# Performance work log

Measured on AMD Instinct MI355X. Metric: run time of the kernel, lower is better.

Reference implementation:

```python
"""Hybrid decoder trunk: 4 post-norm (DeepNorm) layers. Each layer is a macaron
half-step SwiGLU FFN, then one token mixer chosen by layer index mod 3
(0: native sparse attention, 1: HGRN2 gated linear recurrence, 2: sliding-window
GQA with attention sinks), then a second half-step SwiGLU FFN. Every mixer is causal.
Input x: (BATCH, SEQ, D_MODEL) float32. Output: (BATCH, SEQ, D_MODEL).
"""
import math
import jax, jax.numpy as jnp
from jax import lax
import numpy as np

D_MODEL = 1024
BATCH = 8
SEQ = 4096
DEPTH = 4

N_MIXERS = 3
REL_BUCKETS = 32
REL_EXACT = REL_BUCKETS // 2
REL_MAX_DIST = 128
ATTN_HEADS = 16
HEAD_DIM = D_MODEL // ATTN_HEADS
NSA_KV_HEADS = 4
NSA_QPG = ATTN_HEADS // NSA_KV_HEADS
CMP_STRIDE = 16
CMP_LEN = 2 * CMP_STRIDE
CMP_HIDDEN = 2 * HEAD_DIM
SEL_BLOCK = 64
SEL_COUNT = 16
NSA_WINDOW = 512
NSA_QBLOCK = 64
NSA_IN = ATTN_HEADS * HEAD_DIM + 6 * NSA_KV_HEADS * HEAD_DIM + 3 * ATTN_HEADS
HGRN_HEADS = 8
HGRN_KDIM = D_MODEL // HGRN_HEADS
HGRN_VDIM = D_MODEL // HGRN_HEADS
HGRN_CHUNK = 64
SWA_KV_HEADS = 2
SWA_QPG = ATTN_HEADS // SWA_KV_HEADS
SWA_WINDOW = 128
SWA_BLOCK = SWA_WINDOW
SWA_IN = ATTN_HEADS * HEAD_DIM + 2 * SWA_KV_HEADS * HEAD_DIM
D_FF = 2816
LN_EPS = 1e-5
RMS_EPS = 1e-6
NEG_INF = -1e30
N_NSA = len(range(0, DEPTH, N_MIXERS))
N_HGRN = len(range(1, DEPTH, N_MIXERS))
N_SWA = len(range(2, DEPTH, N_MIXERS))


F32 = jnp.float32


def _layer_norm(x, g, b):
    xf = x.astype(F32)
    mu = jnp.mean(xf, axis=-1, keepdims=True)
    xc = xf - mu
    var = jnp.mean(xc * xc, axis=-1, keepdims=True)
    return (xc * lax.rsqrt(var + LN_EPS) * g.astype(F32) + b.astype(F32)).astype(x.dtype)


def _swiglu(x, w_gate, w_up, w_down):
    return (jax.nn.silu(x @ w_gate) * (x @ w_up)) @ w_down


def _t5_bucket(dist):
    n = jnp.maximum(dist, 0)
    nf = jnp.maximum(n, 1).astype(F32)
    large = REL_EXACT + (jnp.log(nf / REL_EXACT) / math.log(REL_MAX_DIST / REL_EXACT)
                         * (REL_BUCKETS - REL_EXACT)).astype(jnp.int32)
    return jnp.where(n < REL_EXACT, n, jnp.minimum(large, REL_BUCKETS - 1))


def _rel_bias(table, dist):
    return jnp.moveaxis(table[_t5_bucket(dist)], -1, 0).astype(F32)


def _masked_softmax(logits, valid):
    p = jax.nn.softmax(jnp.where(valid, logits.astype(F32), NEG_INF), axis=-1)
    return jnp.where(valid, p, 0.0)


def _lower_bounds(lb_param):
    sm = jax.nn.softmax(lb_param.astype(F32), axis=0)
    return jnp.cumsum(sm, axis=0) - sm[0]


def _nsa(x, w_in, w_out, cmp_pos, cmp_w1, cmp_w2, rel_bias):
    B, T, _ = x.shape
    dt = x.dtype
    G, Q, Dh = NSA_KV_HEADS, NSA_QPG, HEAD_DIM
    n_cmp = T // CMP_STRIDE - 1
    n_blk = T // SEL_BLOCK
    n_sel = min(SEL_COUNT, n_blk)
    n_qb = T // NSA_QBLOCK
    scale = Dh ** -0.5
    kvw = G * Dh
    h = x @ w_in
    sizes = [ATTN_HEADS * Dh] + [kvw] * 6
    q, k_c, v_c, k_s, v_s, k_w, v_w, gate = jnp.split(h, np.cumsum(sizes).tolist(), axis=-1)

    def heads(z):
        return z.reshape(B, T, G, Dh)

    def compress(z, pos, w1, w2):
        ch = heads(z).reshape(B, T // CMP_STRIDE, CMP_STRIDE, G, Dh)
        blk = jnp.concatenate([ch[:, :-1], ch[:, 1:]], axis=2) + pos[:, None, :]
        hid = jax.nn.gelu(jnp.einsum('bnlgd,lde->bnge', blk, w1))
        return jnp.einsum('bnge,ed->bgnd', hid, w2)

    kc = compress(k_c, cmp_pos[0], cmp_w1[0], cmp_w2[0])
    vc = compress(v_c, cmp_pos[1], cmp_w1[1], cmp_w2[1])
    cmp_end = CMP_STRIDE * jnp.arange(n_cmp, dtype=jnp.int32) + CMP_LEN - 1
    ci = np.arange(n_cmp)[:, None]
    bj = np.arange(n_blk)[None, :]
    overlap = jnp.asarray(((CMP_STRIDE * ci < SEL_BLOCK * (bj + 1)) &
                           (CMP_STRIDE * ci + CMP_LEN > SEL_BLOCK * bj)).astype(np.float32))

    def sel_blocks(z):
        return heads(z).reshape(B, n_blk, SEL_BLOCK, G, Dh).transpose(0, 3, 1, 2, 4)

    ks, vs = sel_blocks(k_s), sel_blocks(v_s)

    def win_keys(z):
        return jnp.pad(heads(z).transpose(0, 2, 1, 3), ((0, 0), (0, 0), (NSA_WINDOW, 0), (0, 0)))

    kw, vw = win_keys(k_w), win_keys(v_w)
    q_blocks = q.reshape(B, n_qb, NSA_QBLOCK, G, Q, Dh).transpose(1, 0, 3, 4, 2, 5)
    g_blocks = jax.nn.sigmoid(gate.astype(F32)).reshape(B, n_qb, NSA_QBLOCK, G, Q, 3).transpose(1, 0, 3, 4, 2, 5)
    bi = jnp.arange(B)[:, None, None, None]
    gi = jnp.arange(G)[None, :, None, None]
    tab_g = rel_bias.reshape(REL_BUCKETS, G, Q).transpose(1, 0, 2)
    blk_ids = jnp.arange(n_blk, dtype=jnp.int32)
    tok_in_blk = jnp.arange(SEL_BLOCK, dtype=jnp.int32)
    win_off = jnp.arange(NSA_WINDOW + NSA_QBLOCK, dtype=jnp.int32)

    def block(args):
        qb, gb, qi = args
        t = qi * NSA_QBLOCK + jnp.arange(NSA_QBLOCK, dtype=jnp.int32)
        d_c = t[:, None] - cmp_end[None, :]
        l_c = (jnp.einsum('bgqtd,bgnd->bgqtn', qb, kc).astype(F32) * scale
               + _rel_bias(rel_bias, d_c).reshape(G, Q, NSA_QBLOCK, n_cmp))
        p_c = _masked_softmax(l_c, d_c >= 0)
        o_c = jnp.einsum('bgqtn,bgnd->bgqtd', p_c.astype(dt), vc)
        imp = jnp.einsum('bgqtn,nj->bgtj', p_c, overlap)
        cur = (t // SEL_BLOCK)[:, None]
        forced = (blk_ids == 0) | (blk_ids == cur) | (blk_ids == cur - 1)
        imp = jnp.where(blk_ids > cur, -1e9, jnp.where(forced, 1e9, imp))
        _, idx = lax.top_k(imp, n_sel)
        k_g = ks[bi, gi, idx].reshape(B, G, NSA_QBLOCK, n_sel * SEL_BLOCK, Dh)
        v_g = vs[bi, gi, idx].reshape(B, G, NSA_QBLOCK, n_sel * SEL_BLOCK, Dh)
        pos = (idx[..., None] * SEL_BLOCK + tok_in_blk).reshape(B, G, NSA_QBLOCK, n_sel * SEL_BLOCK)
        d_s = t[:, None] - pos
        b_s = tab_g[gi, _t5_bucket(d_s)].transpose(0, 1, 4, 2, 3).astype(F32)
        l_s = jnp.einsum('bgqtd,bgtsd->bgqts', qb, k_g).astype(F32) * scale + b_s
        p_s = _masked_softmax(l_s, (d_s >= 0)[:, :, None])
        o_s = jnp.einsum('bgqts,bgtsd->bgqtd', p_s.astype(dt), v_g)
        start = qi * NSA_QBLOCK
        k_wb = lax.dynamic_slice_in_dim(kw, start, NSA_WINDOW + NSA_QBLOCK, axis=2)
        v_wb = lax.dynamic_slice_in_dim(vw, start, NSA_WINDOW + NSA_QBLOCK, axis=2)
        s_abs = start - NSA_WINDOW + win_off
        d_w = t[:, None] - s_abs[None, :]
        valid_w = (d_w >= 0) & (d_w < NSA_WINDOW) & (s_abs >= 0)[None, :]
        l_w = (jnp.einsum('bgqtd,bgsd->bgqts', qb, k_wb).astype(F32) * scale
               + _rel_bias(rel_bias, d_w).reshape(G, Q, NSA_QBLOCK, NSA_WINDOW + NSA_QBLOCK))
        p_w = _masked_softmax(l_w, valid_w)
        o_w = jnp.einsum('bgqts,bgsd->bgqtd', p_w.astype(dt), v_wb)
        return (gb[..., 0:1] * o_c + gb[..., 1:2] * o_s + gb[..., 2:3] * o_w).astype(dt)

    o = lax.map(block, (q_blocks, g_blocks, jnp.arange(n_qb, dtype=jnp.int32)))
    o = o.transpose(1, 0, 4, 2, 3, 5).reshape(B, T, D_MODEL)
    return o @ w_out


def _hgrn2(x, w_in, w_out, norm_gain, lb):
    B, T, _ = x.shape
    H, K, V, C = HGRN_HEADS, HGRN_KDIM, HGRN_VDIM, HGRN_CHUNK
    n_ch = T // C
    h = (x @ w_in).astype(F32)
    zq, zf, zi, zg = jnp.split(h, 4, axis=-1)
    lbf = lb.astype(F32)
    q = jax.nn.silu(zq)
    log_f = jnp.logaddexp(jnp.log(lbf), jnp.log1p(-lbf) + jax.nn.log_sigmoid(zf))
    k = (1.0 - lbf) * jax.nn.sigmoid(-zf)

    def chunks(z, d):
        return z.reshape(B, n_ch, C, H, d).transpose(1, 0, 3, 2, 4)

    causal = jnp.tril(jnp.ones((C, C), dtype=bool))[None, None, :, :, None]

    def step(S, inp):
        qc, kc, vc, gc = inp
        bcum = jnp.cumsum(gc, axis=2)
        o_inter = jnp.einsum('bhck,bhkv->bhcv', qc * jnp.exp(bcum), S)
        diff = jnp.where(causal, bcum[:, :, :, None, :] - bcum[:, :, None, :, :], -jnp.inf)
        a = jnp.einsum('bhtk,bhsk,bhtsk->bhts', qc, kc, jnp.exp(diff))
        o_intra = jnp.einsum('bhts,bhsv->bhtv', a, vc)
        b_last = bcum[:, :, -1]
        S_new = (jnp.exp(b_last)[..., None] * S
                 + jnp.einsum('bhsk,bhsv->bhkv', kc * jnp.exp(b_last[:, :, None] - bcum), vc))
        return S_new, o_inter + o_intra

    S0 = jnp.zeros((B, H, K, V), F32)
    _, o = lax.scan(step, S0, (chunks(q, K), chunks(k, K), chunks(zi, V), chunks(log_f, K)))
    o = o.transpose(1, 0, 3, 2, 4).reshape(B, T, H, V)
    o = o * lax.rsqrt(jnp.mean(o * o, axis=-1, keepdims=True) + RMS_EPS) * norm_gain.astype(F32)
    o = o * jax.nn.silu(zg.reshape(B, T, H, V))
    return o.reshape(B, T, D_MODEL).astype(x.dtype) @ w_out


def _swa(x, w_in, w_out, sinks, rel_bias):
    B, T, _ = x.shape
    nb = T // SWA_BLOCK
    Kv, Q, Dh, L = SWA_KV_HEADS, SWA_QPG, HEAD_DIM, SWA_BLOCK
    scale = Dh ** -0.5
    h = x @ w_in
    q, k, v = jnp.split(h, [ATTN_HEADS * Dh, ATTN_HEADS * Dh + Kv * Dh], axis=-1)
    q = q.reshape(B, nb, L, Kv, Q, Dh)

    def band(z):
        z = jnp.pad(z.reshape(B, T, Kv, Dh), ((0, 0), (L, 0), (0, 0), (0, 0))).reshape(B, nb + 1, L, Kv, Dh)
        return jnp.concatenate([z[:, :-1], z[:, 1:]], axis=2)

    kb, vb = band(k), band(v)
    tl = jnp.arange(L, dtype=jnp.int32)
    sl = jnp.arange(2 * L, dtype=jnp.int32)
    dist = tl[:, None] + L - sl[None, :]
    bias = _rel_bias(rel_bias, dist).reshape(Kv, Q, L, 2 * L)
    abs_s = jnp.arange(nb, dtype=jnp.int32)[:, None] * L - L + sl[None, :]
    valid = ((dist >= 0) & (dist < SWA_WINDOW))[None] & (abs_s >= 0)[:, None, :]
    logits = jnp.einsum('bntgqd,bnsgd->bngqts', q, kb).astype(F32) * scale + bias
    logits = jnp.where(valid[None, :, None, None], logits, NEG_INF)
    sink = sinks.astype(F32).reshape(Kv, Q)[None, None, :, :, None, None]
    m = jnp.maximum(jnp.max(logits, axis=-1, keepdims=True), sink)
    e = jnp.exp(logits - m)
    p = e / (jnp.sum(e, axis=-1, keepdims=True) + jnp.exp(sink - m))
    o = jnp.einsum('bngqts,bnsgd->bntgqd', p.astype(x.dtype), vb).reshape(B, T, D_MODEL)
    return o @ w_out


def setup_inputs(seed: int = 0) -> dict:
    key = jax.random.key(seed)
    ks = jax.random.split(key, 22)
    beta = (8.0 * DEPTH) ** -0.25
    D = D_MODEL

    def nrm(k, shape, scale):
        return jax.random.normal(k, shape, F32) * scale

    return {
        'x': nrm(ks[0], (BATCH, SEQ, D), 1.0),
        'rel_bias': nrm(ks[1], (REL_BUCKETS, ATTN_HEADS), 0.5),
        'ln_gain': 1.0 + nrm(ks[2], (DEPTH, 3, D), 0.02),
        'ln_bias': nrm(ks[3], (DEPTH, 3, D), 0.02),
        'ffn1_w_gate': nrm(ks[4], (DEPTH, D, D_FF), D ** -0.5),
        'ffn1_w_up': nrm(ks[5], (DEPTH, D, D_FF), D ** -0.5),
        'ffn1_w_down': nrm(ks[6], (DEPTH, D_FF, D), beta * D_FF ** -0.5),
        'ffn2_w_gate': nrm(ks[7], (DEPTH, D, D_FF), D ** -0.5),
        'ffn2_w_up': nrm(ks[8], (DEPTH, D, D_FF), D ** -0.5),
        'ffn2_w_down': nrm(ks[9], (DEPTH, D_FF, D), beta * D_FF ** -0.5),
        'nsa_w_in': nrm(ks[10], (N_NSA, D, NSA_IN), D ** -0.5),
        'nsa_w_out': nrm(ks[11], (N_NSA, D, D), beta * D ** -0.5),
        'nsa_cmp_pos': nrm(ks[12], (N_NSA, 2, CMP_LEN, HEAD_DIM), 0.1),
        'nsa_cmp_w1': nrm(ks[13], (N_NSA, 2, CMP_LEN, HEAD_DIM, CMP_HIDDEN), (CMP_LEN * HEAD_DIM) ** -0.5),
        'nsa_cmp_w2': nrm(ks[14], (N_NSA, 2, CMP_HIDDEN, HEAD_DIM), CMP_HIDDEN ** -0.5),
        'hgrn_w_in': nrm(ks[15], (N_HGRN, D, 4 * D), D ** -0.5),
        'hgrn_w_out': nrm(ks[16], (N_HGRN, D, D), beta * D ** -0.5),
        'hgrn_norm_gain': 1.0 + nrm(ks[17], (N_HGRN, HGRN_VDIM), 0.02),
        'hgrn_lb': nrm(ks[18], (DEPTH, D), 1.0),
        'swa_w_in': nrm(ks[19], (N_SWA, D, SWA_IN), D ** -0.5),
        'swa_w_out': nrm(ks[20], (N_SWA, D, D), beta * D ** -0.5),
        'swa_sinks': nrm(ks[21], (N_SWA, ATTN_HEADS), 0.5),
    }


def reference(x, rel_bias, ln_gain, ln_bias, ffn1_w_gate, ffn1_w_up, ffn1_w_down,
              ffn2_w_gate, ffn2_w_up, ffn2_w_down, nsa_w_in, nsa_w_out, nsa_cmp_pos,
              nsa_cmp_w1, nsa_cmp_w2, hgrn_w_in, hgrn_w_out, hgrn_norm_gain, hgrn_lb,
              swa_w_in, swa_w_out, swa_sinks):
    alpha = (2.0 * DEPTH) ** 0.25
    lbs = _lower_bounds(hgrn_lb)
    for i in range(DEPTH):
        x = _layer_norm(alpha * x + 0.5 * _swiglu(x, ffn1_w_gate[i], ffn1_w_up[i], ffn1_w_down[i]),
                        ln_gain[i, 0], ln_bias[i, 0])
        kind, slot = i % N_MIXERS, i // N_MIXERS
        if kind == 0:
            y = _nsa(x, nsa_w_in[slot], nsa_w_out[slot], nsa_cmp_pos[slot], nsa_cmp_w1[slot],
                     nsa_cmp_w2[slot], rel_bias)
        elif kind == 1:
            y = _hgrn2(x, hgrn_w_in[slot], hgrn_w_out[slot], hgrn_norm_gain[slot], lbs[i])
        else:
            y = _swa(x, swa_w_in[slot], swa_w_out[slot], swa_sinks[slot], rel_bias)
        x = _layer_norm(alpha * x + y, ln_gain[i, 1], ln_bias[i, 1])
        x = _layer_norm(alpha * x + 0.5 * _swiglu(x, ffn2_w_gate[i], ffn2_w_up[i], ffn2_w_down[i]),
                        ln_gain[i, 2], ln_bias[i, 2])
    return x
```

## Files before the change

kernel.hip:

```cpp
#include <hip/hip_runtime.h>
#include <hip/hip_cooperative_groups.h>
#include <cstdio>
namespace cg = cooperative_groups;

typedef unsigned short bf16_t;
typedef short bf16x8 __attribute__((ext_vector_type(8)));
typedef short s16x4 __attribute__((ext_vector_type(4)));
typedef float f32x4 __attribute__((ext_vector_type(4)));
typedef float f32x16 __attribute__((ext_vector_type(16)));
typedef unsigned u32x2 __attribute__((ext_vector_type(2)));
typedef unsigned u32x4 __attribute__((ext_vector_type(4)));
#define LAS __attribute__((address_space(3)))
#define DI __device__ __forceinline__

constexpr int MTOK = 32768, DM = 1024, DFF = 2816, SEQ = 4096, NB = 8;
constexpr float ALPHA = 1.681792830507429f;
constexpr size_t MiB = 1ull << 20;
constexpr size_t W_GU1 = 0, W_D1 = 11534336, W_GU2 = 17301504, W_D2 = 28835840, W_IN = 34603008, W_OUT = 42991616,
                 W_W1T = 45088768, W_W2T = 46137344, W_C = 46170112;
constexpr size_t C_GU1 = W_C, C_GU2 = C_GU1 + 2 * 5632 * 4, C_IN = C_GU2 + 2 * 5632 * 4, C_POSB = C_IN + 2 * 4096 * 4,
                 C_LBV = C_POSB + 2 * 256 * 4, C_BTAB = C_LBV + 1024 * 4, C_END = C_BTAB + 16 * 132 * 4;
constexpr size_t WS_TB = 48 * MiB, WS_BIG = 112 * MiB, WS_O = 432 * MiB, WS_MISC = 496 * MiB;
constexpr size_t WS_STATS = WS_MISC, WS_SUMSQ = WS_STATS + 3 * MiB, WS_KC = WS_SUMSQ + 1 * MiB, WS_VC = WS_KC + 1 * MiB, WS_BAR = WS_VC + 1 * MiB, WS_END = WS_BAR + 16384;
static_assert(C_END <= 48 * MiB, "weights region");
constexpr int LDS_BYTES = 144 * 1024;

struct P {
  const float *x, *rel_bias, *ln_gain, *ln_bias, *f1g, *f1u, *f1d, *f2g, *f2u, *f2d, *nsa_win, *nsa_wout, *nsa_pos, *nsa_w1, *nsa_w2,
      *hg_win, *hg_wout, *hg_gain, *hg_lb, *swa_win, *swa_wout, *swa_sinks;
  float* out; unsigned char* ws;
};

DI unsigned pk2(float a, float b) { typedef __bf16 bf2 __attribute__((ext_vector_type(2))); bf2 v; v[0] = (__bf16)a; v[1] = (__bf16)b; return __builtin_bit_cast(unsigned, v); }
DI bf16_t f2bf(float a) { return __builtin_bit_cast(unsigned short, (__bf16)a); }
DI float bf2f(bf16_t v) { return __uint_as_float(((unsigned)v) << 16); }
DI int lane_id_() { int l; asm volatile("v_mbcnt_lo_u32_b32 %0, -1, 0\n\tv_mbcnt_hi_u32_b32 %0, -1, %0" : "=v"(l)); return l; }
DI float sigmoidf_(float v) { return 1.0f / (1.0f + __expf(-v)); }


#define XB_TMO      128
#define XB_XCNT(j)  (256  + 64 * (j))
#define XB_XSUB(j)  (1280 + 64 * (j))
#define XB_XGEN(j)  (2304 + 64 * (j))
#define XB_TOP      3328
#define XB_TOPGEN   3392
#define XCD_BAR_WORDS 3456
#define XB_SPIN_CAP (1u << 20)
DI unsigned xb_ld(unsigned* p)              { return __hip_atomic_load(p, __ATOMIC_RELAXED, __HIP_MEMORY_SCOPE_AGENT); }
DI unsigned xb_add(unsigned* p, unsigned v) { return __hip_atomic_fetch_add(p, v, __ATOMIC_RELAXED, __HIP_MEMORY_SCOPE_AGENT); }
DI unsigned xb_xcc_id() { return (unsigned)__builtin_amdgcn_s_getreg((3 << 11) | 20) & 0xFu; }
#define XB_SPIN(cond, bar) do { unsigned _sp = 0; while (cond) { __builtin_amdgcn_s_sleep(1); \
    if ((++_sp & 255u) == 0u) { if (xb_ld(&(bar)[XB_TMO])) break; if (_sp > XB_SPIN_CAP) { atomicAdd(&(bar)[XB_TMO], 1u); break; } } } } while (0)
struct XcdBarrier { unsigned* bar; unsigned x; volatile LAS unsigned* st; };
DI XcdBarrier xcd_barrier_post(int wv, unsigned* bar, volatile LAS unsigned* st) {
  XcdBarrier b; b.bar = bar; b.x = xb_xcc_id(); b.st = st;
  if (wv == 0 && lane_id_() == 0) (void)xb_add(&bar[XB_XCNT(b.x)], 1u);
  return b;
}
DI void xcd_barrier_complete(unsigned* bar, unsigned x, unsigned& nloc, unsigned& nx) {
  const unsigned G = gridDim.x * gridDim.y * gridDim.z;
  unsigned sum, cnt, mine, sp = 0u;
  for (;;) {
    sum = 0u; cnt = 0u; mine = 0u;
#pragma unroll 1
    for (unsigned j = 0; j < 16; ++j) { const unsigned c = xb_ld(&bar[XB_XCNT(j)]); sum += c; cnt += (c > 0u) ? 1u : 0u; mine = (j == x) ? c : mine; }
    if (sum == G) break;
    __builtin_amdgcn_s_sleep(1);
    if ((++sp & 255u) == 0u) { if (xb_ld(&bar[XB_TMO])) break; if (sp > XB_SPIN_CAP) { atomicAdd(&bar[XB_TMO], 1u); break; } }
  }
  nloc = mine > 0u ? mine : 1u; nx = cnt > 0u ? cnt : 1u;
}
DI void xcd_barrier(int wv, const XcdBarrier& b) {
  asm volatile("s_waitcnt vmcnt(0)" ::: "memory");
  __syncthreads();
  if (wv == 0 && lane_id_() == 0) {
    unsigned* bar = b.bar;
    __builtin_amdgcn_s_waitcnt(0);
    unsigned nloc = b.st[0], nx = b.st[1];
    if (nloc == 0u) { xcd_barrier_complete(bar, b.x, nloc, nx); b.st[0] = nloc; b.st[1] = nx; }
    const unsigned old = xb_add(&bar[XB_XSUB(b.x)], 1u);
    const unsigned gen = old / nloc;
    if (old + 1u == (gen + 1u) * nloc) {
      __builtin_amdgcn_fence(__ATOMIC_RELEASE, "agent");
      asm volatile("s_waitcnt vmcnt(0)" ::: "memory");
      const unsigned og = xb_add(&bar[XB_TOP], 1u);
      const unsigned tg = og / nx;
      if (og + 1u == (tg + 1u) * nx) xb_add(&bar[XB_TOPGEN], 1u);
      else XB_SPIN(xb_ld(&bar[XB_TOPGEN]) == tg, bar);
      __builtin_amdgcn_fence(__ATOMIC_ACQUIRE, "agent");
      xb_add(&bar[XB_XGEN(b.x)], 1u);
      asm volatile("s_waitcnt vmcnt(0)" ::: "memory");
    } else {
      XB_SPIN(xb_ld(&bar[XB_XGEN(b.x)]) == gen, bar);
      __builtin_amdgcn_fence(__ATOMIC_ACQUIRE, "agent");
      asm volatile("s_waitcnt vmcnt(0)" ::: "memory");
    }
  }
  __syncthreads();
}

namespace pg8 {
constexpr int BM = 256, BK = 64, HALF = 128, HTB = HALF * BK * 2, STAGE_BYTES = 8 * HTB, NXCD = 8, WGM = 8;
DI int lds_byte(int r, int c) { const int st = (r >> 4) * 2 + (c >> 5), rr = r & 15, cc = c & 31, ob = rr * 64 + cc * 2; return st * 1024 + (ob ^ (((ob >> 9) & 1) << 5)); }
DI void stage_rc(int b, int& R, int& C) { const int st = b / 1024, sb = b % 1024, swz = sb ^ (((sb >> 9) & 1) << 5); R = (st >> 1) * 16 + swz / 64; C = (st & 1) * 32 + (swz % 64) / 2; }
struct Unit { int pm, pn; };
struct Gemm { const bf16_t* A; const bf16_t* Bt; int M, N, K; };
struct StaticOrder {
  int nM, nN, nwg, G, c;
  DI void init(int M, int N, int G_, int c_) { nM = M / BM; nN = N / BM; nwg = nM * nN; G = G_; c = c_; }
  DI bool next(int i, Unit& u) const {
    const long L = (long)i * G + c; if (L >= nwg) return false;
    int wgid = (int)L; { const int q = nwg / NXCD, r = nwg % NXCD, xcd = wgid % NXCD, off = wgid / NXCD; wgid = (xcd < r ? xcd * (q + 1) : r * (q + 1) + (xcd - r) * q) + off; }
    const int nig = WGM * nN, gid = wgid / nig, fm = gid * WGM, gsz = (nM - fm) < WGM ? (nM - fm) : WGM;
    u.pm = fm + ((wgid % nig) % gsz); u.pn = (wgid % nig) / gsz; return true;
  }
};
template <class Epi>
DI void gemm_phase(int wv, LAS unsigned char* lds, const Gemm g, const StaticOrder& S, const Epi& E) {
  int tid_ = wv * 64 + lane_id_(); asm volatile("" : "+v"(tid_)); const int tid = tid_, wid = __builtin_amdgcn_readfirstlane(tid >> 6), lane = tid & 63, wr = wid >> 2, wc = wid & 3, fr = lane & 15, fq = lane >> 4;
  const int K = g.K, nt = K / BK;
  unsigned voffA[2];
#pragma unroll
  for (int i = 0; i < 2; ++i) { int R, C; stage_rc(tid * 16 + i * 8192, R, C); voffA[i] = (unsigned)(R * K + C) * 2u; }
  const size_t kstep = (size_t)(BK * 2), hstep = (size_t)HALF * K * 2, tstep = 2 * hstep;
  const unsigned ldsw = (unsigned)wid * 1024u;
  const int aoff = lds_byte(wr * 64 + fr, fq * 8), boff = lds_byte(wc * 32 + fr, fq * 8);
#define PG8_SA(b, h) (((b) * 2 + (h)) * HTB)
#define PG8_SB(b, h) ((4 + (b) * 2 + (h)) * HTB)
#define PG8_STAGE(bufoff, gbase, voff) do { _Pragma("unroll") for (int _i = 0; _i < 2; ++_i) \
    __builtin_amdgcn_global_load_lds((const unsigned*)((const char*)(gbase) + (voff)[_i]), (LAS unsigned*)(lds + (bufoff) + ldsw + _i * 8192), 16, 0, 0); } while (0)
#define PG8_LDA(dst, b, h) do { _Pragma("unroll") for (int m = 0; m < 4; ++m) _Pragma("unroll") for (int k = 0; k < 2; ++k) dst[m][k] = *(const LAS bf16x8*)(lds + PG8_SA(b, h) + aoff + m * 2048 + k * 1024); } while (0)
#define PG8_LDB(dst, b, h) do { _Pragma("unroll") for (int n = 0; n < 2; ++n) _Pragma("unroll") for (int k = 0; k < 2; ++k) dst[n][k] = *(const LAS bf16x8*)(lds + PG8_SB(b, h) + boff + n * 2048 + k * 1024); } while (0)
#define PG8_MMA(ai, bj, At, Bt) do { __builtin_amdgcn_s_setprio(1); _Pragma("unroll") for (int m = 0; m < 4; ++m) _Pragma("unroll") for (int n = 0; n < 2; ++n) _Pragma("unroll") for (int k = 0; k < 2; ++k) \
    acc[ai][bj][m][n] = __builtin_amdgcn_mfma_f32_16x16x32_bf16(Bt[n][k], At[m][k], acc[ai][bj][m][n], 0, 0, 0); __builtin_amdgcn_s_setprio(0); } while (0)
#define PG8_WAIT_V(n) asm volatile("s_waitcnt vmcnt(" #n ")" ::: "memory")
#define PG8_WAIT_L(n) asm volatile("s_waitcnt lgkmcnt(" #n ")" ::: "memory")
#define PG8_BAR __builtin_amdgcn_s_barrier()
#define PG8_SCHED __builtin_amdgcn_sched_barrier(0)
  Unit cur, nxt; int ui = 0;
  if (!S.next(0, cur)) return;
  f32x4 acc[2][2][4][2];
#pragma unroll
  for (int a = 0; a < 2; ++a)
#pragma unroll
    for (int b = 0; b < 2; ++b)
#pragma unroll
      for (int m = 0; m < 4; ++m)
#pragma unroll
        for (int n = 0; n < 2; ++n) acc[a][b][m][n] = (f32x4){0.f, 0.f, 0.f, 0.f};
  bf16x8 At[4][2], B0[2][2], B1[2][2];
  const char* cA = (const char*)g.A + (size_t)cur.pm * tstep; const char* cB = (const char*)g.Bt + (size_t)cur.pn * tstep;
  PG8_STAGE(PG8_SB(0, 0), cB, voffA); PG8_STAGE(PG8_SA(0, 0), cA, voffA); PG8_STAGE(PG8_SB(0, 1), cB + hstep, voffA); PG8_STAGE(PG8_SA(0, 1), cA + hstep, voffA);
  if (wr == 1) PG8_BAR;
  PG8_WAIT_V(4); PG8_BAR;
  PG8_STAGE(PG8_SB(1, 0), cB + kstep, voffA); PG8_STAGE(PG8_SA(1, 0), cA + kstep, voffA); PG8_STAGE(PG8_SB(1, 1), cB + hstep + kstep, voffA);
  PG8_WAIT_V(6); PG8_BAR;
  for (;;) {
    const bool has_next = S.next(ui + 1, nxt);
    const char* nA = has_next ? (const char*)g.A + (size_t)nxt.pm * tstep : cA; const char* nB = has_next ? (const char*)g.Bt + (size_t)nxt.pn * tstep : cB;
    for (int t = 0; t < nt; t += 2) {
      const bool last = (t == nt - 2);
      const char* a1 = cA + (size_t)(t + 1) * kstep;
      const char* a2 = last ? nA : cA + (size_t)(t + 2) * kstep; const char* b2 = last ? nB : cB + (size_t)(t + 2) * kstep;
      const char* a3 = a2 + kstep; const char* b3 = b2 + kstep;
      PG8_LDB(B0, 0, 0); PG8_SCHED; PG8_LDA(At, 0, 0); PG8_STAGE(PG8_SA(1, 1), a1 + hstep, voffA);
      PG8_WAIT_L(8); PG8_BAR; PG8_WAIT_L(0); PG8_MMA(0, 0, At, B0); PG8_BAR; PG8_SCHED;
      PG8_LDB(B1, 0, 1); PG8_STAGE(PG8_SB(0, 0), b2, voffA);
      PG8_BAR; PG8_WAIT_L(0); PG8_MMA(0, 1, At, B1); PG8_BAR;
      PG8_LDA(At, 0, 1); PG8_STAGE(PG8_SA(0, 0), a2, voffA);
      PG8_BAR; PG8_WAIT_L(0); PG8_MMA(1, 0, At, B0); PG8_BAR; PG8_SCHED;
      PG8_STAGE(PG8_SB(0, 1), b2 + hstep, voffA);
      PG8_WAIT_V(6); PG8_BAR; PG8_MMA(1, 1, At, B1); PG8_BAR;
      PG8_LDB(B0, 1, 0); PG8_SCHED; PG8_LDA(At, 1, 0); PG8_STAGE(PG8_SA(0, 1), a2 + hstep, voffA);
      PG8_WAIT_L(8); PG8_BAR; PG8_WAIT_L(0); PG8_MMA(0, 0, At, B0); PG8_BAR; PG8_SCHED;
      PG8_LDB(B1, 1, 1); PG8_STAGE(PG8_SB(1, 0), b3, voffA);
      PG8_BAR; PG8_WAIT_L(0); PG8_MMA(0, 1, At, B1); PG8_BAR;
      PG8_LDA(At, 1, 1); PG8_STAGE(PG8_SA(1, 0), a3, voffA);
      PG8_BAR; PG8_WAIT_L(0); PG8_MMA(1, 0, At, B0); PG8_BAR; PG8_SCHED;
      PG8_STAGE(PG8_SB(1, 1), b3 + hstep, voffA);
      PG8_WAIT_V(6); PG8_BAR; PG8_MMA(1, 1, At, B1); PG8_BAR;
    }
    E(acc, cur, wr, wc, fr, fq);
    if (!has_next) break;
#pragma unroll
    for (int a = 0; a < 2; ++a)
#pragma unroll
      for (int b = 0; b < 2; ++b)
#pragma unroll
        for (int m = 0; m < 4; ++m)
#pragma unroll
          for (int n = 0; n < 2; ++n) acc[a][b][m][n] = (f32x4){0.f, 0.f, 0.f, 0.f};
    cur = nxt; cA = nA; cB = nB; ++ui;
  }
  PG8_WAIT_V(0);
  if (wr == 0) PG8_BAR;
  PG8_BAR;
}
}
DI void row_affine(const float* stats, int row, float& a, float& bb, float& mu, float& rstd) {
  if (stats) { const float s = stats[2 * row], ss = stats[2 * row + 1]; mu = s * (1.0f / 1024.0f); const float var = fmaxf(ss * (1.0f / 1024.0f) - mu * mu, 0.f); rstd = rsqrtf(var + 1e-5f); a = rstd; bb = -rstd * mu; }
  else { a = 1.f; bb = 0.f; mu = 0.f; rstd = 1.f; }
}
struct EpiUp {
  bf16_t* H; const float* stats; const float* c1; const float* c2;
  DI void operator()(const f32x4 (&acc)[2][2][4][2], const pg8::Unit& u, int wr, int wc, int fr, int fq) const {
    const int colg = u.pn * 256 + wc * 32 + 4 * fq, hcol = u.pn * 128 + wc * 32 + 4 * fq;
    f32x4 c1g[2], c2g[2], c1u[2], c2u[2];
#pragma unroll
    for (int n = 0; n < 2; ++n) { c1g[n] = *(const f32x4*)(c1 + colg + 16 * n); c2g[n] = *(const f32x4*)(c2 + colg + 16 * n); c1u[n] = *(const f32x4*)(c1 + colg + 128 + 16 * n); c2u[n] = *(const f32x4*)(c2 + colg + 128 + 16 * n); }
#pragma unroll
    for (int ai = 0; ai < 2; ++ai)
#pragma unroll
      for (int m = 0; m < 4; ++m) {
        const int row = u.pm * 256 + ai * 128 + wr * 64 + m * 16 + fr; float a, bb, mu, rstd; row_affine(stats, row, a, bb, mu, rstd);
#pragma unroll
        for (int n = 0; n < 2; ++n) {
          const f32x4 gv = acc[ai][0][m][n] * a + c1g[n] * bb + c2g[n], uv = acc[ai][1][m][n] * a + c1u[n] * bb + c2u[n];
          float h[4];
#pragma unroll
          for (int j = 0; j < 4; ++j) h[j] = gv[j] * sigmoidf_(gv[j]) * uv[j];
          u32x2 w; w.x = pk2(h[0], h[1]); w.y = pk2(h[2], h[3]);
          *(u32x2*)(H + (size_t)row * DFF + hcol + 16 * n) = w;
        }
        asm volatile("" ::: "memory");
      }
  }
};
struct EpiRes {
  float* T; const float* Tin; const float* stats_prev; const float* g; const float* b; float* stats_new; bf16_t* tb; float scale;
  DI void operator()(const f32x4 (&acc)[2][2][4][2], const pg8::Unit& u, int wr, int wc, int fr, int fq) const {
    const int col0 = u.pn * 256 + wc * 32 + 4 * fq;
    f32x4 gv[2][2], bv[2][2];
#pragma unroll
    for (int bj = 0; bj < 2; ++bj)
#pragma unroll
      for (int n = 0; n < 2; ++n) { gv[bj][n] = *(const f32x4*)(g + col0 + bj * 128 + 16 * n); bv[bj][n] = *(const f32x4*)(b + col0 + bj * 128 + 16 * n); }
#pragma unroll
    for (int ai = 0; ai < 2; ++ai)
#pragma unroll
      for (int m = 0; m < 4; ++m) {
        const int row = u.pm * 256 + ai * 128 + wr * 64 + m * 16 + fr; float a, bb, mu, rstd; row_affine(stats_prev, row, a, bb, mu, rstd);
        float rs = 0.f, rq = 0.f;
#pragma unroll
        for (int bj = 0; bj < 2; ++bj)
#pragma unroll
          for (int n = 0; n < 2; ++n) {
            const size_t off = (size_t)row * DM + col0 + bj * 128 + 16 * n;
            f32x4 tp = *(const f32x4*)(Tin + off);
            if (stats_prev) tp = (tp - mu) * rstd * gv[bj][n] + bv[bj][n];
            const f32x4 tn = tp * ALPHA + acc[ai][bj][m][n] * scale;
            *(f32x4*)(T + off) = tn;
            u32x2 w; w.x = pk2(tn[0], tn[1]); w.y = pk2(tn[2], tn[3]); *(u32x2*)(tb + off) = w;
            rs += tn[0] + tn[1] + tn[2] + tn[3]; rq += tn[0] * tn[0] + tn[1] * tn[1] + tn[2] * tn[2] + tn[3] * tn[3];
          }
        rs += __shfl_xor(rs, 16); rs += __shfl_xor(rs, 32); rq += __shfl_xor(rq, 16); rq += __shfl_xor(rq, 32);
        if (fq == 0) { atomicAdd(stats_new + 2 * row, rs); atomicAdd(stats_new + 2 * row + 1, rq); }
        asm volatile("" ::: "memory");
      }
  }
};
struct EpiIn {
  int mode; bf16_t* h; int ld; const float* stats; const float* c1; const float* c2; const float* lbv;
  bf16_t *hq, *hk, *hv, *hg; _Float16* hlf;
  template <int SECT>
  DI void body(const f32x4 (&acc)[2][2][4][2], const pg8::Unit& u, int wr, int wc, int fr, int fq) const {
    const int col0 = u.pn * 256 + wc * 32 + 4 * fq;
#pragma unroll
    for (int ai = 0; ai < 2; ++ai)
#pragma unroll
      for (int m = 0; m < 4; ++m) {
        const int row = u.pm * 256 + ai * 128 + wr * 64 + m * 16 + fr; float a, bb, mu, rstd; row_affine(stats, row, a, bb, mu, rstd);
#pragma unroll
        for (int bj = 0; bj < 2; ++bj)
#pragma unroll
          for (int n = 0; n < 2; ++n) {
            const int col = col0 + bj * 128 + 16 * n;
            const f32x4 v = acc[ai][bj][m][n] * a + (*(const f32x4*)(c1 + col)) * bb + *(const f32x4*)(c2 + col);
            if (SECT < 0) { u32x2 w; w.x = pk2(v[0], v[1]); w.y = pk2(v[2], v[3]); *(u32x2*)(h + (size_t)row * ld + col) = w; }
            else {
              const int cc = col & 1023; const size_t off = (size_t)row * 1024 + cc;
              if (SECT == 0 || SECT == 3) { u32x2 w; w.x = pk2(v[0] * sigmoidf_(v[0]), v[1] * sigmoidf_(v[1])); w.y = pk2(v[2] * sigmoidf_(v[2]), v[3] * sigmoidf_(v[3])); *(u32x2*)((SECT == 0 ? hq : hg) + off) = w; }
              else if (SECT == 1) {
                const f32x4 lb = *(const f32x4*)(lbv + cc); float kk[4]; typedef _Float16 h4 __attribute__((ext_vector_type(4))); h4 lf;
#pragma unroll
                for (int j = 0; j < 4; ++j) { kk[j] = (1.0f - lb[j]) / (1.0f + __expf(v[j])); lf[j] = (_Float16)__logf(1.0f - kk[j]); }
                u32x2 w; w.x = pk2(kk[0], kk[1]); w.y = pk2(kk[2], kk[3]); *(u32x2*)(hk + off) = w; *(h4*)(hlf + off) = lf;
              }
              else { u32x2 w; w.x = pk2(v[0], v[1]); w.y = pk2(v[2], v[3]); *(u32x2*)(hv + off) = w; }
            }
          }
        asm volatile("" ::: "memory");
      }
  }
  DI void operator()(const f32x4 (&acc)[2][2][4][2], const pg8::Unit& u, int wr, int wc, int fr, int fq) const {
    if (mode == 0) body<-1>(acc, u, wr, wc, fr, fq);
    else { const int sect = u.pn >> 2;
      if (sect == 0) body<0>(acc, u, wr, wc, fr, fq); else if (sect == 1) body<1>(acc, u, wr, wc, fr, fq); else if (sect == 2) body<2>(acc, u, wr, wc, fr, fq); else body<3>(acc, u, wr, wc, fr, fq); }
  }
};

DI void conv_strip(int wv, LAS unsigned char* lds, const float* src, int ldn, int K, int n0, int nvalid, bf16_t* dst, int dstrow0, const float* g, const float* b, float* c1, float* c2) {
  LAS bf16_t* tile = (LAS bf16_t*)lds;
  LAS float* red = (LAS float*)(lds + 64 * 72 * 2);
  int tid_ = wv * 64 + lane_id_(); asm volatile("" : "+v"(tid_)); const int tid = tid_, kr = tid >> 4, nc = (tid & 15) * 4;
  const bool colok = (n0 + nc) < nvalid;
  float s1[4] = {0.f, 0.f, 0.f, 0.f}, s2[4] = {0.f, 0.f, 0.f, 0.f};
  for (int k0 = 0; k0 < K; k0 += 64) {
    f32x4 w[2];
#pragma unroll
    for (int rr = 0; rr < 2; ++rr) { const int k = k0 + kr + rr * 32; w[rr] = colok ? *(const f32x4*)(src + (size_t)k * ldn + n0 + nc) : (f32x4){0.f, 0.f, 0.f, 0.f}; }
    __syncthreads();
#pragma unroll
    for (int rr = 0; rr < 2; ++rr) { const int k = k0 + kr + rr * 32; const float gk = g ? g[k] : 1.0f, bk = b ? b[k] : 0.0f;
#pragma unroll
      for (int j = 0; j < 4; ++j) { const bf16_t v = f2bf(w[rr][j] * gk); tile[(nc + j) * 72 + kr + rr * 32] = v; s1[j] += bf2f(v); s2[j] += bk * w[rr][j]; } }
    __syncthreads();
    { const int n = tid >> 3, kc = (tid & 7) * 8; *(u32x4*)(dst + (size_t)(dstrow0 + n) * K + k0 + kc) = *(const LAS u32x4*)(tile + n * 72 + kc); }
  }
  if (c1) {
    __syncthreads();
#pragma unroll
    for (int j = 0; j < 4; ++j) { red[kr * 64 + nc + j] = s1[j]; red[2048 + kr * 64 + nc + j] = s2[j]; }
    __syncthreads();
    if (tid < 128) { const int n = tid & 63, which = tid >> 6; float s = 0.f; for (int i = 0; i < 32; ++i) s += red[which * 2048 + i * 64 + n]; (which ? c2 : c1)[dstrow0 + n] = s; }
  }
  __syncthreads();
}

DI void convert_phase(int wv, const P& p, int L, LAS unsigned char* lds) {
  const int kind = L % 3, slot = L / 3;
  const int nin = kind == 0 ? 44 : (kind == 1 ? 64 : 20);
  const int njobs = 208 + nin + 16 + (kind == 0 ? 6 : 0);
  unsigned char* ws = p.ws;
  for (int j = blockIdx.x; j < njobs; j += gridDim.x) {
    if (j < 208) {
      const int f = j / 104, jj = j % 104;
      const float* lg = p.ln_gain + (size_t)(L * 3 + (f == 0 ? -1 : 1)) * DM; const float* lbias = p.ln_bias + (size_t)(L * 3 + (f == 0 ? -1 : 1)) * DM;
      const bool fold = !(L == 0 && f == 0);
      float* cbase = (float*)(ws + (f == 0 ? C_GU1 : C_GU2));
      if (jj < 88) {
        const int up = jj / 44, s = jj % 44, n0 = s * 64;
        const float* src = (f == 0 ? (up ? p.f1u : p.f1g) : (up ? p.f2u : p.f2g)) + (size_t)L * DM * DFF;
        conv_strip(wv, lds, src, DFF, DM, n0, DFF, (bf16_t*)(ws + (f == 0 ? W_GU1 : W_GU2)), (n0 >> 7) * 256 + (n0 & 127) + up * 128, fold ? lg : nullptr, fold ? lbias : nullptr, cbase, cbase + 5632);
      } else {
        const int s = jj - 88;
        const float* src = (f == 0 ? p.f1d : p.f2d) + (size_t)L * DFF * DM;
        conv_strip(wv, lds, src, DM, DFF, s * 64, DM, (bf16_t*)(ws + (f == 0 ? W_D1 : W_D2)), s * 64, nullptr, nullptr, nullptr, nullptr);
      }
    } else if (j < 208 + nin) {
      const int s = j - 208; const float* lg = p.ln_gain + (size_t)(L * 3) * DM; const float* lbias = p.ln_bias + (size_t)(L * 3) * DM;
      const float* src = kind == 0 ? p.nsa_win + (size_t)slot * DM * 2608 : (kind == 1 ? p.hg_win + (size_t)slot * DM * 4096 : p.swa_win + (size_t)slot * DM * 1280);
      const int ldn = kind == 0 ? 2608 : (kind == 1 ? 4096 : 1280);
      float* cbase = (float*)(ws + C_IN);
      conv_strip(wv, lds, src, ldn, DM, s * 64, ldn, (bf16_t*)(ws + W_IN), s * 64, lg, lbias, cbase, cbase + 4096);
    } else if (j < 208 + nin + 16) {
      const int s = j - 208 - nin;
      const float* src = kind == 0 ? p.nsa_wout + (size_t)slot * DM * DM : (kind == 1 ? p.hg_wout + (size_t)slot * DM * DM : p.swa_wout + (size_t)slot * DM * DM);
      conv_strip(wv, lds, src, DM, DM, s * 64, DM, (bf16_t*)(ws + W_OUT), s * 64, nullptr, nullptr, nullptr, nullptr);
    } else {
      const int s = j - 208 - nin - 16;
      if (s < 4) { const int kv = s >> 1, st = s & 1; float* pb = (float*)(ws + C_POSB) + kv * 256;
        conv_strip(wv, lds, p.nsa_w1 + ((size_t)slot * 2 + kv) * 2048 * 128, 128, 2048, st * 64, 128, (bf16_t*)(ws + W_W1T) + (size_t)kv * 128 * 2048, st * 64, nullptr, p.nsa_pos + ((size_t)slot * 2 + kv) * 2048, pb + 128, pb); }
      else { const int kv = s - 4; conv_strip(wv, lds, p.nsa_w2 + ((size_t)slot * 2 + kv) * 128 * 64, 64, 128, 0, 64, (bf16_t*)(ws + W_W2T) + (size_t)kv * 64 * 128, 0, nullptr, nullptr, nullptr, nullptr); }
    }
  }
}

DI void init_phase(int wv, const P& p) {
  int tid_ = wv * 64 + lane_id_(); asm volatile("" : "+v"(tid_)); const size_t gtid = (size_t)blockIdx.x * 512 + tid_, gsz = (size_t)gridDim.x * 512;
  for (size_t i = gtid; i < (4 * MiB) / 16; i += gsz) ((f32x4*)(p.ws + WS_STATS))[i] = (f32x4){0.f, 0.f, 0.f, 0.f};
  for (size_t i = gtid; i < (size_t)MTOK * DM / 4; i += gsz) { const f32x4 v = ((const f32x4*)p.x)[i]; u32x2 w; w.x = pk2(v[0], v[1]); w.y = pk2(v[2], v[3]); ((u32x2*)(p.ws + WS_TB))[i] = w; }
  if (gtid < 16 * 132) { const int hd = (int)gtid / 132, d = (int)gtid % 132; int bk;
    if (d < 16) bk = d; else { const float v = logf((float)d / 16.0f) / 2.0794415416798357f * 16.0f; bk = 16 + (int)v; if (bk > 31 || d >= 128) bk = 31; }
    ((float*)(p.ws + C_BTAB))[gtid] = p.rel_bias[bk * 16 + hd]; }
  if (gtid < 1024) { const float a0 = p.hg_lb[gtid], a1 = p.hg_lb[1024 + gtid], a2 = p.hg_lb[2048 + gtid], a3 = p.hg_lb[3072 + gtid];
    const float mx = fmaxf(fmaxf(a0, a1), fmaxf(a2, a3)); const float e0 = expf(a0 - mx), e1 = expf(a1 - mx), e2 = expf(a2 - mx), e3 = expf(a3 - mx);
    ((float*)(p.ws + C_LBV))[gtid] = e1 / (e0 + e1 + e2 + e3); }
}

DI void final_ln(int wv, const P& p, const float* stats, const float* g, const float* b) {
  int tid_ = wv * 64 + lane_id_(); asm volatile("" : "+v"(tid_)); const size_t gtid = (size_t)blockIdx.x * 512 + tid_, gsz = (size_t)gridDim.x * 512;
  for (size_t i = gtid; i < (size_t)MTOK * DM / 4; i += gsz) {
    const int row = (int)(i >> 8), c = (int)(i & 255) * 4; float a, bb, mu, rstd; row_affine(stats, row, a, bb, mu, rstd);
    const f32x4 v = ((const f32x4*)p.out)[i]; ((f32x4*)p.out)[i] = (v - mu) * rstd * (*(const f32x4*)(g + c)) + *(const f32x4*)(b + c);
  }
}
#define MFMA32(a, b, c) __builtin_amdgcn_mfma_f32_32x32x16_bf16((a), (b), (c), 0, 0, 0)
#define MFMA16(a, b, c) __builtin_amdgcn_mfma_f32_16x16x32_bf16((a), (b), (c), 0, 0, 0)
DI int crow(int reg, int h) { return (reg & 3) + 8 * (reg >> 2) + 4 * h; }
constexpr int KS_STRIDE = 72;

struct KVRegs { u32x4 k; bf16x8 v; };
DI void kv_load(KVRegs& r, const bf16_t* kg, const bf16_t* vg, size_t ldg, int tid) {
  asm volatile("" : "+v"(tid));
  const int key = tid >> 3, d8 = (tid & 7) * 8;
  r.k = *(const u32x4*)(kg + (size_t)key * ldg + d8); r.v = *(const bf16x8*)(vg + (size_t)key * ldg + d8);
}
DI void kv_store(const KVRegs& r, LAS bf16_t* Ks, LAS bf16_t* Vt, int vstride, int vcol0, int tid) {
  asm volatile("" : "+v"(tid));
  const int key = tid >> 3, d8 = (tid & 7) * 8;
  *(LAS u32x4*)(Ks + key * KS_STRIDE + d8) = r.k;
#pragma unroll
  for (int i = 0; i < 8; ++i) Vt[(d8 + i) * vstride + vcol0 + key] = (bf16_t)r.v[i];
}
DI void attn_scores(const LAS bf16_t* Ks, const bf16x8 (&qf)[4], int r, int h, f32x16 (&s)[2]) {
#pragma unroll
  for (int sub = 0; sub < 2; ++sub) {
    f32x16 a;
#pragma unroll
    for (int i = 0; i < 16; ++i) a[i] = 0.f;
#pragma unroll
    for (int ks = 0; ks < 4; ++ks) { const bf16x8 kf = *(const LAS bf16x8*)(Ks + (sub * 32 + r) * KS_STRIDE + ks * 16 + 8 * h); a = MFMA32(kf, qf[ks], a); }
    s[sub] = a;
  }
}
constexpr float QK_SCALE2 = 0.125f * 1.4426950408889634f;
DI void attn_logits(f32x16 (&s)[2], int t, int tw, int nt, int h, int base, int stride, int dmax, bool ok, const LAS float* btl) {
  const int dmin = tw - (base + 63 * stride), dmaxw = tw + nt - 1 - base;
  const bool far = dmin >= 128, interior = dmin >= 0 && dmaxw < dmax;
  const float bfar = btl[128];
  if (far && interior) {
#pragma unroll
    for (int sub = 0; sub < 2; ++sub)
#pragma unroll
      for (int reg = 0; reg < 16; ++reg) s[sub][reg] = ok ? s[sub][reg] * QK_SCALE2 + bfar : -1e30f;
  } else {
#pragma unroll
    for (int sub = 0; sub < 2; ++sub)
#pragma unroll
      for (int reg = 0; reg < 16; ++reg) {
        const int kk = sub * 32 + crow(reg, h); const int d = t - (base + kk * stride);
        const bool valid = (d >= 0) && (d < dmax) && ok;
        float bias; if (far) bias = bfar; else { const int di = d < 0 ? 0 : (d > 128 ? 128 : d); bias = btl[di]; }
        s[sub][reg] = valid ? s[sub][reg] * QK_SCALE2 + bias : -1e30f;
      }
  }
}
DI void attn_pv(const LAS bf16_t* Vt, int vstride, const f32x16 (&p)[2], f32x16 (&O)[2], int r, int h) {
#pragma unroll
  for (int sub = 0; sub < 2; ++sub)
#pragma unroll
    for (int s2 = 0; s2 < 2; ++s2) {
      u32x4 pp;
#pragma unroll
      for (int j = 0; j < 4; ++j) pp[j] = pk2(p[sub][8 * s2 + 2 * j], p[sub][8 * s2 + 2 * j + 1]);
      const bf16x8 pf = __builtin_bit_cast(bf16x8, pp);
#pragma unroll
      for (int dt = 0; dt < 2; ++dt) {
        const LAS bf16_t* vp = Vt + (dt * 32 + r) * vstride + sub * 32 + 16 * s2 + 4 * h;
        const s16x4 lo = *(const LAS s16x4*)vp, hi = *(const LAS s16x4*)(vp + 8);
        const bf16x8 vf = __builtin_shufflevector(lo, hi, 0, 1, 2, 3, 4, 5, 6, 7);
        O[dt] = MFMA32(vf, pf, O[dt]);
      }
    }
}
template <bool WITH_O>
DI void attn_online(f32x16 (&s)[2], float& m, float& l, f32x16 (&O)[2]) {
  float mx = -1e30f;
#pragma unroll
  for (int sub = 0; sub < 2; ++sub)
#pragma unroll
    for (int reg = 0; reg < 16; ++reg) mx = fmaxf(mx, s[sub][reg]);
  mx = fmaxf(mx, __shfl_xor(mx, 32));
  const float mn = fmaxf(m, mx);
  const bool grow = mn > m;
  float ls = 0.f;
#pragma unroll
  for (int sub = 0; sub < 2; ++sub)
#pragma unroll
    for (int reg = 0; reg < 16; ++reg) { const float e = __builtin_amdgcn_exp2f(s[sub][reg] - mn); s[sub][reg] = e; ls += e; }
  if (__any(grow)) {
    const float al = __builtin_amdgcn_exp2f(m - mn); m = mn;
    l = l * al + ls;
    if (WITH_O) {
#pragma unroll
      for (int dt = 0; dt < 2; ++dt)
#pragma unroll
        for (int reg = 0; reg < 16; ++reg) O[dt][reg] *= al;
    }
  } else l += ls;
}
DI void attn_tile(const LAS bf16_t* Ks, const LAS bf16_t* Vt, int vstride, const bf16x8 (&qf)[4], f32x16 (&O)[2], float& m, float& l,
                  int t, int tw, int nt, int r, int h, int base, int stride, int dmax, bool ok, const LAS float* btl) {
  f32x16 s[2];
  attn_scores(Ks, qf, r, h, s);
  attn_logits(s, t, tw, nt, h, base, stride, dmax, ok, btl);
  attn_online<true>(s, m, l, O);
  attn_pv(Vt, vstride, s, O, r, h);
}
DI void zero_o(f32x16 (&O)[2]) {
#pragma unroll
  for (int dt = 0; dt < 2; ++dt)
#pragma unroll
    for (int reg = 0; reg < 16; ++reg) O[dt][reg] = 0.f;
}

DI void nsa_compress_phase(int wv, const P& p, LAS unsigned char* lds) {
  const bf16_t* hb = (const bf16_t*)(p.ws + WS_BIG); const int ld = 2816;
  int tid_ = wv * 64 + lane_id_(); asm volatile("" : "+v"(tid_)); const int tid = tid_, wid = tid >> 6, lane = tid & 63, fr = lane & 15, fq = lane >> 4;
  LAS bf16_t* hid = (LAS bf16_t*)lds + wid * 16 * 136;
  for (int base = blockIdx.x * 8; base < 1024; base += gridDim.x * 8) {
    const int task = base + wid;
    const int kv = task >> 9, b = (task >> 6) & 7, g = (task >> 4) & 3, n0 = (task & 15) * 16;
    const bf16_t* w1t = (const bf16_t*)(p.ws + W_W1T) + (size_t)kv * 128 * 2048; const bf16_t* w2t = (const bf16_t*)(p.ws + W_W2T) + (size_t)kv * 64 * 128;
    const float* posb = (const float*)(p.ws + C_POSB) + kv * 256;
    const int colb = 1024 + kv * 256 + g * 64;
    int n = n0 + fr; if (n > 254) n = 254;
    f32x4 acc[8];
#pragma unroll
    for (int i = 0; i < 8; ++i) acc[i] = (f32x4){0.f, 0.f, 0.f, 0.f};
    for (int l = 0; l < 32; ++l) {
#pragma unroll
      for (int dk = 0; dk < 2; ++dk) {
        const bf16x8 af = *(const bf16x8*)(hb + (size_t)(b * SEQ + 16 * n + l) * ld + colb + dk * 32 + fq * 8);
#pragma unroll
        for (int nt = 0; nt < 8; ++nt) { const bf16x8 bfr = *(const bf16x8*)(w1t + (size_t)(nt * 16 + fr) * 2048 + l * 64 + dk * 32 + fq * 8); acc[nt] = MFMA16(af, bfr, acc[nt]); }
      }
    }
#pragma unroll
    for (int nt = 0; nt < 8; ++nt) { const float pbv = posb[nt * 16 + fr];
#pragma unroll
      for (int j = 0; j < 4; ++j) { const float v = acc[nt][j] + pbv; const float u = 0.7978845608028654f * (v + 0.044715f * v * v * v); const float th = 1.0f - 2.0f / (1.0f + __expf(2.0f * u));
        hid[(4 * fq + j) * 136 + nt * 16 + fr] = f2bf(0.5f * v * (1.0f + th)); } }
    __syncthreads();
    f32x4 o[4];
#pragma unroll
    for (int i = 0; i < 4; ++i) o[i] = (f32x4){0.f, 0.f, 0.f, 0.f};
#pragma unroll
    for (int ks = 0; ks < 4; ++ks) { const bf16x8 af = *(const LAS bf16x8*)(hid + fr * 136 + ks * 32 + fq * 8);
#pragma unroll
      for (int nt = 0; nt < 4; ++nt) { const bf16x8 bfr = *(const bf16x8*)(w2t + (size_t)(nt * 16 + fr) * 128 + ks * 32 + fq * 8); o[nt] = MFMA16(af, bfr, o[nt]); } }
    bf16_t* dst = (bf16_t*)(p.ws + (kv ? WS_VC : WS_KC)) + (size_t)((b * 4 + g) * 256) * 64;
#pragma unroll
    for (int nt = 0; nt < 4; ++nt)
#pragma unroll
      for (int j = 0; j < 4; ++j) { const int nn = n0 + 4 * fq + j; dst[(size_t)nn * 64 + nt * 16 + fr] = nn > 254 ? (bf16_t)0 : f2bf(o[nt][j]); }
    __syncthreads();
  }
}

DI void nsa_attn_phase(int wv, const P& p, LAS unsigned char* lds) {
  const bf16_t* hb = (const bf16_t*)(p.ws + WS_BIG); const int ld = 2816;
  bf16_t* ob = (bf16_t*)(p.ws + WS_O);
  LAS bf16_t* KsB[2] = {(LAS bf16_t*)lds, (LAS bf16_t*)(lds + 17920)}; LAS bf16_t* VtB[2] = {(LAS bf16_t*)(lds + 9216), (LAS bf16_t*)(lds + 17920 + 9216)};
  LAS bf16_t* KC = (LAS bf16_t*)(lds + 35840); LAS bf16_t* VCT = (LAS bf16_t*)(lds + 72704);
  LAS float* OUTL = (LAS float*)(lds + 35840);
  LAS float* G4s = (LAS float*)(lds + 105984); LAS float* Lsm = (LAS float*)(lds + 122368); LAS float* BT = (LAS float*)(lds + 138752);
  LAS unsigned* SELM = (LAS unsigned*)(lds + 140864); LAS unsigned* UNI = (LAS unsigned*)(lds + 141376);
  for (int it = blockIdx.x; it < 2048; it += gridDim.x) {
    int tid_ = wv * 64 + lane_id_(); asm volatile("" : "+v"(tid_)); const int tid = tid_, wid = wv, lane = tid & 63, r = lane & 31, h = lane >> 5, tl = r >> 2, hd = r & 3;
    const int c = it & 255, ii = it >> 8, bg = c >> 3, b = bg >> 2, g = bg & 3, j8 = c & 7;
    const int qi = (ii & 1) ? (16 * (ii >> 1) + 15 - j8) : (16 * (ii >> 1) + j8);
    const int t0 = 64 * qi, tw = t0 + 8 * wid, t = tw + tl, head = g * 4 + hd;
    const int nct = (4 * qi + 2) / 64 + 1;
    __syncthreads();
    { KVRegs ka, kb; const bf16_t* kcg = (const bf16_t*)(p.ws + WS_KC) + (size_t)((b * 4 + g) * 256) * 64; const bf16_t* vcg = (const bf16_t*)(p.ws + WS_VC) + (size_t)((b * 4 + g) * 256) * 64;
      kv_load(ka, kcg, vcg, 64, tid); if (nct > 1) kv_load(kb, kcg + 64 * 64, vcg + 64 * 64, 64, tid);
      kv_store(ka, KC, VCT, 260, 0, tid); if (nct > 1) kv_store(kb, KC + 64 * KS_STRIDE, VCT, 260, 64, tid);
      if (nct > 2) { kv_load(ka, kcg + 128 * 64, vcg + 128 * 64, 64, tid); if (nct > 3) kv_load(kb, kcg + 192 * 64, vcg + 192 * 64, 64, tid);
        kv_store(ka, KC + 128 * KS_STRIDE, VCT, 260, 128, tid); if (nct > 3) kv_store(kb, KC + 192 * KS_STRIDE, VCT, 260, 192, tid); } }
    for (int i = tid; i < 4 * 132; i += 512) BT[i] = ((const float*)(p.ws + C_BTAB))[g * 4 * 132 + i] * 1.4426950408889634f;
    if (tid < 128) SELM[tid] = 0u; if (tid < 2) UNI[tid] = 0u;
    bf16x8 qf[4];
#pragma unroll
    for (int ks = 0; ks < 4; ++ks) qf[ks] = *(const bf16x8*)(hb + (size_t)(b * SEQ + t) * ld + head * 64 + ks * 16 + 8 * h);
    const size_t rowoff = (size_t)(b * SEQ + t) * ld;
    const float gc = sigmoidf_(bf2f(hb[rowoff + 2560 + head * 3 + 0])), gs = sigmoidf_(bf2f(hb[rowoff + 2560 + head * 3 + 1])), gw = sigmoidf_(bf2f(hb[rowoff + 2560 + head * 3 + 2]));
    const LAS float* btl = BT + hd * 132;
    KVRegs kvr; { const size_t go = (size_t)(b * SEQ) * ld + g * 64; kv_load(kvr, hb + go + 1536, hb + go + 1792, ld, tid); }
    __syncthreads();
    f32x16 O[2];
    float m = -1e30f, l = 0.f;
#pragma unroll 1
    for (int tile = 0; tile < nct; ++tile) { f32x16 s[2]; attn_scores(KC + tile * 64 * KS_STRIDE, qf, r, h, s); attn_logits(s, t, tw, 8, h, 16 * (tile * 64) + 31, 16, 0x7fffffff, true, btl); attn_online<false>(s, m, l, O); }
    { const float lt = l + __shfl_xor(l, 32); const float inv = (m > -1e29f && lt > 0.f) ? 1.0f / lt : 0.f;
      zero_o(O);
#pragma unroll 1
      for (int tile = 0; tile < nct; ++tile) {
        f32x16 s[2]; attn_scores(KC + tile * 64 * KS_STRIDE, qf, r, h, s); attn_logits(s, t, tw, 8, h, 16 * (tile * 64) + 31, 16, 0x7fffffff, true, btl);
        LAS float* gp = G4s + (8 * wid + tl) * 64 + 16 * tile + h; asm volatile("" : "+v"(gp));
#pragma unroll
        for (int sub = 0; sub < 2; ++sub) {
#pragma unroll
          for (int reg = 0; reg < 16; ++reg) { const float v = s[sub][reg]; s[sub][reg] = v > -1e29f ? __builtin_amdgcn_exp2f(v - m) * inv : 0.f; }
#pragma unroll
          for (int lg = 0; lg < 4; ++lg) { float G = s[sub][4 * lg] + s[sub][4 * lg + 1] + s[sub][4 * lg + 2] + s[sub][4 * lg + 3], Lv = s[sub][4 * lg + 3];
            G += __shfl_xor(G, 1); G += __shfl_xor(G, 2); Lv += __shfl_xor(Lv, 1); Lv += __shfl_xor(Lv, 2);
            if (hd == 0) { gp[8 * sub + 2 * lg] = G; gp[4096 + 8 * sub + 2 * lg] = Lv; } }
        }
        attn_pv(VCT + tile * 64, 260, s, O, r, h);
      }
    }
    __syncthreads();
#pragma unroll
    for (int dt = 0; dt < 2; ++dt)
#pragma unroll
      for (int reg = 0; reg < 16; ++reg) OUTL[(dt * 16 + reg) * 512 + tid] = gc * O[dt][reg];
    if (qi < 16) { const unsigned long long full = (qi == 63) ? ~0ull : ((1ull << (qi + 1)) - 1ull);
      int tsel = tid; asm volatile("" : "+v"(tsel));
      if (tsel < 64) { SELM[2 * tsel] = (unsigned)full; SELM[2 * tsel + 1] = (unsigned)(full >> 32); } if (tsel == 0) { UNI[0] = (unsigned)full; UNI[1] = (unsigned)(full >> 32); } }
    else {
      int tsel = tid; asm volatile("" : "+v"(tsel));
      const int tok = tsel >> 3, jj = tsel & 7, hiJ = qi - 2;
#pragma unroll
      for (int e = 0; e < 8; ++e) { const int j = jj * 8 + e; if (j >= 1 && j <= hiJ) G4s[tok * 64 + j] += Lsm[tok * 64 + j - 1]; }
      __syncthreads();
      float mine[8]; int cnt[8];
#pragma unroll
      for (int e = 0; e < 8; ++e) { const int j = jj * 8 + e; mine[e] = (j >= 1 && j <= hiJ) ? G4s[tok * 64 + j] : 0.f; cnt[e] = 0; }
      for (int j2 = 1; j2 <= hiJ; ++j2) { const float v = G4s[tok * 64 + j2];
#pragma unroll
        for (int e = 0; e < 8; ++e) { const int j = jj * 8 + e; cnt[e] += (v > mine[e] || (v == mine[e] && j2 < j)) ? 1 : 0; } }
      unsigned long long bits = 0ull;
#pragma unroll
      for (int e = 0; e < 8; ++e) { const int j = jj * 8 + e; if (j >= 1 && j <= hiJ && cnt[e] < 13) bits |= 1ull << j; }
      if (jj == 0) bits |= 1ull | (1ull << qi) | (1ull << (qi - 1));
      const unsigned blo = (unsigned)bits, bhi = (unsigned)(bits >> 32);
      if (blo) { atomicOr((unsigned*)&SELM[2 * tok], blo); atomicOr((unsigned*)&UNI[0], blo); }
      if (bhi) { atomicOr((unsigned*)&SELM[2 * tok + 1], bhi); atomicOr((unsigned*)&UNI[1], bhi); }
    }
    __syncthreads();
    int buf = 0;
    { const unsigned long long selm = (unsigned long long)SELM[2 * (8 * wid + tl)] | ((unsigned long long)SELM[2 * (8 * wid + tl) + 1] << 32);
      unsigned long long rem = (unsigned long long)UNI[0] | ((unsigned long long)UNI[1] << 32);
      m = -1e30f; l = 0.f; zero_o(O);
      const int jw0 = qi > 8 ? qi - 8 : 0;
#pragma unroll 1
      while (rem) {
        const int j = __builtin_ctzll(rem); rem &= rem - 1ull;
        kv_store(kvr, KsB[buf], VtB[buf], 68, 0, tid);
        __syncthreads();
        { const bool more = rem != 0ull; const int jn = more ? __builtin_ctzll(rem) : jw0;
          const size_t go = (size_t)(b * SEQ + jn * 64) * ld + g * 64; kv_load(kvr, hb + go + (more ? 1536 : 2048), hb + go + (more ? 1792 : 2304), ld, tid); }
        attn_tile(KsB[buf], VtB[buf], 68, qf, O, m, l, t, tw, 8, r, h, j * 64, 1, 0x7fffffff, ((selm >> j) & 1ull) != 0ull, btl);
        buf ^= 1;
      }
      const float lt = l + __shfl_xor(l, 32); const float sc = lt > 0.f ? gs / lt : 0.f;
#pragma unroll
      for (int dt = 0; dt < 2; ++dt)
#pragma unroll
        for (int reg = 0; reg < 16; ++reg) OUTL[(dt * 16 + reg) * 512 + tid] += sc * O[dt][reg];
    }
    { m = -1e30f; l = 0.f; zero_o(O);
#pragma unroll 1
      for (int j = (qi > 8 ? qi - 8 : 0); j <= qi; ++j) {
        kv_store(kvr, KsB[buf], VtB[buf], 68, 0, tid);
        __syncthreads();
        if (j < qi) { const size_t go = (size_t)(b * SEQ + (j + 1) * 64) * ld + g * 64; kv_load(kvr, hb + go + 2048, hb + go + 2304, ld, tid); }
        attn_tile(KsB[buf], VtB[buf], 68, qf, O, m, l, t, tw, 8, r, h, j * 64, 1, 512, true, btl);
        buf ^= 1;
      }
      const float lt = l + __shfl_xor(l, 32); const float sc = lt > 0.f ? gw / lt : 0.f;
#pragma unroll
      for (int dt = 0; dt < 2; ++dt)
#pragma unroll
        for (int reg = 0; reg < 16; ++reg) O[dt][reg] = OUTL[(dt * 16 + reg) * 512 + tid] + sc * O[dt][reg];
    }
    bf16_t* op = ob + (size_t)(b * SEQ + t) * DM + head * 64;
#pragma unroll
    for (int dt = 0; dt < 2; ++dt)
#pragma unroll
      for (int i4 = 0; i4 < 4; ++i4) { u32x2 w; w.x = pk2(O[dt][4 * i4], O[dt][4 * i4 + 1]); w.y = pk2(O[dt][4 * i4 + 2], O[dt][4 * i4 + 3]); *(u32x2*)(op + dt * 32 + 8 * i4 + 4 * h) = w; }
  }
}

DI void swa_attn_phase(int wv, const P& p, int slot, LAS unsigned char* lds) {
  const bf16_t* hb = (const bf16_t*)(p.ws + WS_BIG); const int ld = 1280;
  bf16_t* ob = (bf16_t*)(p.ws + WS_O);
  LAS bf16_t* KsB[2] = {(LAS bf16_t*)lds, (LAS bf16_t*)(lds + 17920)}; LAS bf16_t* VtB[2] = {(LAS bf16_t*)(lds + 9216), (LAS bf16_t*)(lds + 17920 + 9216)};
  LAS float* BT = (LAS float*)(lds + 35840);
  int tid_ = wv * 64 + lane_id_(); asm volatile("" : "+v"(tid_)); const int tid = tid_, wid = tid >> 6, lane = tid & 63, r = lane & 31, h = lane >> 5, tl = r >> 3, hd = r & 7;
  int buf = 0;
  for (int it = blockIdx.x; it < 2048; it += gridDim.x) {
    const int b = it >> 8, kv = (it >> 7) & 1, t0 = (it & 127) * 32;
    const int tw = t0 + 4 * wid, t = tw + tl, head = kv * 8 + hd;
    const int lo = t0 - 127, first = lo <= 0 ? 0 : (lo >> 6), last = (t0 + 31) >> 6;
    KVRegs kvr; { const size_t go = (size_t)(b * SEQ + first * 64) * ld + kv * 64; kv_load(kvr, hb + go + 1024, hb + go + 1152, ld, tid); }
    __syncthreads();
    for (int i = tid; i < 8 * 132; i += 512) BT[i] = ((const float*)(p.ws + C_BTAB))[kv * 8 * 132 + i] * 1.4426950408889634f;
    const size_t rowoff = (size_t)(b * SEQ + t) * ld;
    bf16x8 qf[4];
#pragma unroll
    for (int ks = 0; ks < 4; ++ks) qf[ks] = *(const bf16x8*)(hb + rowoff + head * 64 + ks * 16 + 8 * h);
    const LAS float* btl = BT + hd * 132;
    float m = p.swa_sinks[slot * 16 + head] * 1.4426950408889634f, l = (h == 0) ? 1.0f : 0.0f;
    f32x16 O[2]; zero_o(O);
#pragma unroll 1
    for (int j = first; j <= last; ++j) {
      kv_store(kvr, KsB[buf], VtB[buf], 68, 0, tid);
      __syncthreads();
      if (j < last) { const size_t go = (size_t)(b * SEQ + (j + 1) * 64) * ld + kv * 64; kv_load(kvr, hb + go + 1024, hb + go + 1152, ld, tid); }
      attn_tile(KsB[buf], VtB[buf], 68, qf, O, m, l, t, tw, 4, r, h, j * 64, 1, 128, true, btl);
      buf ^= 1;
    }
    const float lt = l + __shfl_xor(l, 32); const float sc = 1.0f / lt;
    bf16_t* op = ob + (size_t)(b * SEQ + t) * DM + head * 64;
#pragma unroll
    for (int dt = 0; dt < 2; ++dt)
#pragma unroll
      for (int i4 = 0; i4 < 4; ++i4) { u32x2 w; w.x = pk2(sc * O[dt][4 * i4], sc * O[dt][4 * i4 + 1]); w.y = pk2(sc * O[dt][4 * i4 + 2], sc * O[dt][4 * i4 + 3]); *(u32x2*)(op + dt * 32 + 8 * i4 + 4 * h) = w; }
  }
}
constexpr size_t HG_Q = WS_BIG, HG_K = WS_BIG + 64 * MiB, HG_V = WS_BIG + 128 * MiB, HG_G = WS_BIG + 192 * MiB, HG_LF = WS_BIG + 256 * MiB;
DI void hgrn_scan_phase(int wv, const P& p, LAS unsigned char* lds) {
  const bf16_t* hq = (const bf16_t*)(p.ws + HG_Q); const bf16_t* hk = (const bf16_t*)(p.ws + HG_K); const bf16_t* hv = (const bf16_t*)(p.ws + HG_V);
  const _Float16* hlf = (const _Float16*)(p.ws + HG_LF);
  bf16_t* oraw = (bf16_t*)(p.ws + WS_TB); float* sumsq = (float*)(p.ws + WS_SUMSQ);
  LAS bf16_t* Q = (LAS bf16_t*)lds; LAS bf16_t* Kr = (LAS bf16_t*)(lds + 17408); LAS float* BC = (LAS float*)(lds + 34816); LAS bf16_t* KDT = (LAS bf16_t*)(lds + 68608);
  LAS bf16_t* VT = (LAS bf16_t*)(lds + 87040); LAS bf16_t* ST = (LAS bf16_t*)(lds + 91648); LAS bf16_t* AB = (LAS bf16_t*)(lds + 100352);
  LAS float* SEG = (LAS float*)(lds + 109568); LAS float* DEC = (LAS float*)(lds + 111616); LAS _Float16* LF = (LAS _Float16*)(lds + 112128);
  int tid_ = wv * 64 + lane_id_(); asm volatile("" : "+v"(tid_)); const int tid = tid_, wid = tid >> 6, lane = tid & 63, fr = lane & 15, fq = lane >> 4;
  for (int it = blockIdx.x; it < 256; it += gridDim.x) {
    const int b = it >> 5, hh = (it >> 2) & 7, vq = it & 3;
    __syncthreads();
    for (int i = tid; i < 32 * 136 / 2; i += 512) ((LAS unsigned*)ST)[i] = 0u;
    f32x4 sreg[2]; sreg[0] = (f32x4){0.f, 0.f, 0.f, 0.f}; sreg[1] = sreg[0];
    u32x4 pq[2], pkk[2], plf[2], pv;
    const size_t gb = (size_t)(b * SEQ) * 1024 + hh * 128;
    auto prefetch = [&](int c) {
#pragma unroll
      for (int i = 0; i < 2; ++i) { const int idx = tid + 512 * i, row = idx >> 4, c8 = (idx & 15) * 8; const size_t off = gb + (size_t)(c * 64 + row) * 1024 + c8;
        pq[i] = *(const u32x4*)(hq + off); pkk[i] = *(const u32x4*)(hk + off); plf[i] = *(const u32x4*)(hlf + off); }
      if (tid < 256) { const int row = tid >> 2, c8 = (tid & 3) * 8; pv = *(const u32x4*)(hv + gb + (size_t)(c * 64 + row) * 1024 + vq * 32 + c8); }
    };
    prefetch(0);
    for (int c = 0; c < 64; ++c) {
      __syncthreads();
#pragma unroll
      for (int i = 0; i < 2; ++i) { const int idx = tid + 512 * i, row = idx >> 4, c8 = (idx & 15) * 8;
        *(LAS u32x4*)(Q + row * 136 + c8) = pq[i]; *(LAS u32x4*)(Kr + row * 136 + c8) = pkk[i]; *(LAS u32x4*)(LF + row * 128 + c8) = plf[i]; }
      if (tid < 256) { const int row = tid >> 2, c8 = (tid & 3) * 8; const bf16x8 vv = __builtin_bit_cast(bf16x8, pv);
#pragma unroll
        for (int i = 0; i < 8; ++i) VT[(c8 + i) * 72 + row] = (bf16_t)vv[i]; }
      if (c + 1 < 64) prefetch(c + 1);
      __syncthreads();
      const int kx = tid & 127, seg = tid >> 7;
      float bl[16];
      { float run = 0.f;
#pragma unroll
        for (int i = 0; i < 16; ++i) { run += (float)LF[(16 * seg + i) * 128 + kx]; bl[i] = run; }
        SEG[seg * 128 + kx] = run; }
      __syncthreads();
      { float pre = 0.f, blast = 0.f;
#pragma unroll
        for (int s2 = 0; s2 < 4; ++s2) { const float v = SEG[s2 * 128 + kx]; blast += v; if (s2 < seg) pre += v; }
        u32x4 w0, w1; float kd[16];
#pragma unroll
        for (int i = 0; i < 16; ++i) { const float bc = pre + bl[i]; BC[(16 * seg + i) * 132 + kx] = bc; kd[i] = bf2f(Kr[(16 * seg + i) * 136 + kx]) * __expf(blast - bc); }
#pragma unroll
        for (int j = 0; j < 4; ++j) { w0[j] = pk2(kd[2 * j], kd[2 * j + 1]); w1[j] = pk2(kd[8 + 2 * j], kd[8 + 2 * j + 1]); }
        *(LAS u32x4*)(KDT + kx * 72 + 16 * seg) = w0; *(LAS u32x4*)(KDT + kx * 72 + 16 * seg + 8) = w1;
        if (seg == 0) DEC[kx] = __expf(blast); }
      __syncthreads();
      const int mt = wid >> 1, vt = wid & 1;
      f32x4 oacc = (f32x4){0.f, 0.f, 0.f, 0.f}, a0 = oacc, a1 = oacc;
      const int J0 = 2 * vt;
#pragma unroll
      for (int ks = 0; ks < 4; ++ks) {
        const int kb = 32 * ks + 8 * fq, trow = 16 * mt + fr;
        const bf16x8 qv = *(const LAS bf16x8*)(Q + trow * 136 + kb);
        const f32x4 bc0 = *(const LAS f32x4*)(BC + trow * 132 + kb), bc1 = *(const LAS f32x4*)(BC + trow * 132 + kb + 4);
        const f32x4 r0 = *(const LAS f32x4*)(BC + (16 * mt) * 132 + kb), r1 = *(const LAS f32x4*)(BC + (16 * mt) * 132 + kb + 4);
        u32x4 ai, aq;
#pragma unroll
        for (int j = 0; j < 4; ++j) {
          const float q0 = bf2f((bf16_t)qv[2 * j]), q1 = bf2f((bf16_t)qv[2 * j + 1]);
          const float b0 = j < 2 ? bc0[2 * j] : bc1[2 * j - 4], b1 = j < 2 ? bc0[2 * j + 1] : bc1[2 * j - 3];
          const float rr0 = j < 2 ? r0[2 * j] : r1[2 * j - 4], rr1 = j < 2 ? r0[2 * j + 1] : r1[2 * j - 3];
          ai[j] = pk2(q0 * __expf(b0), q1 * __expf(b1)); aq[j] = pk2(q0 * __expf(b0 - rr0), q1 * __expf(b1 - rr1));
        }
        const bf16x8 sb = *(const LAS bf16x8*)(ST + (16 * vt + fr) * 136 + kb);
        oacc = MFMA16(__builtin_bit_cast(bf16x8, ai), sb, oacc);
#pragma unroll
        for (int jj = 0; jj < 2; ++jj) {
          const int J = J0 + jj; if (J > mt) continue;
          const int srow = 16 * J + fr;
          const bf16x8 kv = *(const LAS bf16x8*)(Kr + srow * 136 + kb);
          const f32x4 c0 = *(const LAS f32x4*)(BC + srow * 132 + kb), c1 = *(const LAS f32x4*)(BC + srow * 132 + kb + 4);
          u32x4 bk;
#pragma unroll
          for (int j = 0; j < 4; ++j) {
            const float k0 = bf2f((bf16_t)kv[2 * j]), k1 = bf2f((bf16_t)kv[2 * j + 1]);
            const float b0 = j < 2 ? c0[2 * j] : c1[2 * j - 4], b1 = j < 2 ? c0[2 * j + 1] : c1[2 * j - 3];
            const float rr0 = j < 2 ? r0[2 * j] : r1[2 * j - 4], rr1 = j < 2 ? r0[2 * j + 1] : r1[2 * j - 3];
            bk[j] = pk2(k0 * __expf(fminf(rr0 - b0, 80.f)), k1 * __expf(fminf(rr1 - b1, 80.f)));
          }
          if (jj == 0) a0 = MFMA16(__builtin_bit_cast(bf16x8, aq), __builtin_bit_cast(bf16x8, bk), a0);
          else a1 = MFMA16(__builtin_bit_cast(bf16x8, aq), __builtin_bit_cast(bf16x8, bk), a1);
        }
      }
#pragma unroll
      for (int jj = 0; jj < 2; ++jj) { const int J = J0 + jj;
#pragma unroll
        for (int reg = 0; reg < 4; ++reg) { const int tt = 16 * mt + 4 * fq + reg, ss = 16 * J + fr; const float v = jj == 0 ? a0[reg] : a1[reg];
          AB[tt * 72 + ss] = (J <= mt && ss <= tt) ? f2bf(v) : (bf16_t)0; } }
      __syncthreads();
#pragma unroll
      for (int k2 = 0; k2 < 2; ++k2) {
        const bf16x8 af = *(const LAS bf16x8*)(AB + (16 * mt + fr) * 72 + 32 * k2 + 8 * fq);
        const bf16x8 vb = *(const LAS bf16x8*)(VT + (16 * vt + fr) * 72 + 32 * k2 + 8 * fq);
        oacc = MFMA16(af, vb, oacc);
      }
#pragma unroll
      for (int reg = 0; reg < 4; ++reg) {
        const int tok = b * SEQ + c * 64 + 16 * mt + 4 * fq + reg; const float v = oacc[reg];
        oraw[(size_t)tok * 1024 + hh * 128 + vq * 32 + 16 * vt + fr] = f2bf(v);
        float sq = v * v; sq += __shfl_xor(sq, 1); sq += __shfl_xor(sq, 2); sq += __shfl_xor(sq, 4); sq += __shfl_xor(sq, 8);
        if (fr == 0) atomicAdd(sumsq + (size_t)tok * 8 + hh, sq);
      }
      { const f32x4 dc = *(const LAS f32x4*)(DEC + 16 * wid + 4 * fq);
        sreg[0] *= dc; sreg[1] *= dc;
#pragma unroll
        for (int k2 = 0; k2 < 2; ++k2) {
          const bf16x8 af = *(const LAS bf16x8*)(KDT + (16 * wid + fr) * 72 + 32 * k2 + 8 * fq);
#pragma unroll
          for (int v2 = 0; v2 < 2; ++v2) { const bf16x8 vb = *(const LAS bf16x8*)(VT + (16 * v2 + fr) * 72 + 32 * k2 + 8 * fq); sreg[v2] = MFMA16(af, vb, sreg[v2]); }
        }
#pragma unroll
        for (int v2 = 0; v2 < 2; ++v2) { u32x2 w; w.x = pk2(sreg[v2][0], sreg[v2][1]); w.y = pk2(sreg[v2][2], sreg[v2][3]); *(LAS u32x2*)(ST + (16 * v2 + fr) * 136 + 16 * wid + 4 * fq) = w; }
      }
    }
  }
}
DI void hgrn_norm_phase(int wv, const P& p, int slot) {
  const bf16_t* oraw = (const bf16_t*)(p.ws + WS_TB); const bf16_t* hg = (const bf16_t*)(p.ws + HG_G); const float* sumsq = (const float*)(p.ws + WS_SUMSQ);
  bf16_t* ob = (bf16_t*)(p.ws + WS_O); const float* gain = p.hg_gain + slot * 128;
  int tid_ = wv * 64 + lane_id_(); asm volatile("" : "+v"(tid_)); const size_t gtid = (size_t)blockIdx.x * 512 + tid_, gsz = (size_t)gridDim.x * 512;
  for (size_t i = gtid; i < (size_t)MTOK * 1024 / 8; i += gsz) {
    const size_t e = i * 8; const int row = (int)(e >> 10), col = (int)(e & 1023), hh = col >> 7, vv = col & 127;
    const float rs = rsqrtf(sumsq[(size_t)row * 8 + hh] * (1.0f / 128.0f) + 1e-6f);
    const bf16x8 o8 = *(const bf16x8*)(oraw + e), g8 = *(const bf16x8*)(hg + e);
    u32x4 w;
#pragma unroll
    for (int j = 0; j < 4; ++j) w[j] = pk2(bf2f((bf16_t)o8[2 * j]) * rs * gain[vv + 2 * j] * bf2f((bf16_t)g8[2 * j]), bf2f((bf16_t)o8[2 * j + 1]) * rs * gain[vv + 2 * j + 1] * bf2f((bf16_t)g8[2 * j + 1]));
    *(u32x4*)(ob + e) = w;
  }
}
#ifndef SKIP_MIXERS
#define SKIP_MIXERS 0
#endif
__global__ void __launch_bounds__(512, 2) mega_fwd(P p) {
  extern __shared__ __attribute__((aligned(16))) unsigned char lds_raw[];
  LAS unsigned char* lds = (LAS unsigned char*)lds_raw;
  cg::grid_group grid = cg::this_grid();
  const int wv = __builtin_amdgcn_readfirstlane((int)(threadIdx.x >> 6));
  volatile LAS unsigned* xst = (volatile LAS unsigned*)(lds + LDS_BYTES - 16);
  if (wv == 0 && lane_id_() < 4) xst[lane_id_()] = 0u;
  __syncthreads();
  const XcdBarrier xb = xcd_barrier_post(wv, (unsigned*)(p.ws + WS_BAR), xst);
#define GSYNC() xcd_barrier(wv, xb)
  unsigned char* ws = p.ws;
  float* stats = (float*)(ws + WS_STATS);
  bf16_t* tb = (bf16_t*)(ws + WS_TB); bf16_t* Hb = (bf16_t*)(ws + WS_BIG); bf16_t* ob = (bf16_t*)(ws + WS_O);
  init_phase(wv, p);
  for (int L = 0; L < 4; ++L) {
    convert_phase(wv, p, L, lds);
    if (L == 0) grid.sync(); else GSYNC();
    const int kind = L % 3, slot = L / 3;
    for (int s = 0; s < 3; ++s) {
      const int lnp = L * 3 + s - 1;
      const float* stp = lnp >= 0 ? stats + (size_t)lnp * MTOK * 2 : nullptr;
      pg8::Gemm gr; float scale;
      if (s != 1) {
        pg8::Gemm g; g.A = tb; g.Bt = (const bf16_t*)(ws + (s == 0 ? W_GU1 : W_GU2)); g.M = MTOK; g.N = 5632; g.K = DM;
        pg8::StaticOrder S; S.init(g.M, g.N, gridDim.x, blockIdx.x);
        EpiUp E; E.H = Hb; E.stats = stp; E.c1 = (const float*)(ws + (s == 0 ? C_GU1 : C_GU2)); E.c2 = E.c1 + 5632;
        pg8::gemm_phase(wv, lds, g, S, E);
        GSYNC();
        gr.A = Hb; gr.Bt = (const bf16_t*)(ws + (s == 0 ? W_D1 : W_D2)); gr.M = MTOK; gr.N = DM; gr.K = DFF; scale = 0.5f;
      } else {
        pg8::Gemm g; g.A = tb; g.Bt = (const bf16_t*)(ws + W_IN); g.M = MTOK; g.N = kind == 0 ? 2816 : (kind == 1 ? 4096 : 1280); g.K = DM;
        pg8::StaticOrder S; S.init(g.M, g.N, gridDim.x, blockIdx.x);
        EpiIn E; E.mode = kind == 1 ? 1 : 0; E.h = Hb; E.ld = g.N; E.stats = stp; E.c1 = (const float*)(ws + C_IN); E.c2 = E.c1 + 4096; E.lbv = (const float*)(ws + C_LBV);
        E.hq = (bf16_t*)(ws + HG_Q); E.hk = (bf16_t*)(ws + HG_K); E.hv = (bf16_t*)(ws + HG_V); E.hg = (bf16_t*)(ws + HG_G); E.hlf = (_Float16*)(ws + HG_LF);
        pg8::gemm_phase(wv, lds, g, S, E);
        GSYNC();
#if !SKIP_MIXERS
        if (kind == 0) {
#ifndef NO_CMP
          nsa_compress_phase(wv, p, lds);
#endif
          GSYNC();
#ifndef NO_NSA
          nsa_attn_phase(wv, p, lds);
#endif
        }
        else if (kind == 1) {
#ifndef NO_HGRN
          hgrn_scan_phase(wv, p, lds);
#endif
          GSYNC(); hgrn_norm_phase(wv, p, slot); }
        else {
#ifndef NO_SWA
          swa_attn_phase(wv, p, slot, lds);
#endif
        }
#endif
        GSYNC();
        gr.A = ob; gr.Bt = (const bf16_t*)(ws + W_OUT); gr.M = MTOK; gr.N = DM; gr.K = DM; scale = 1.0f;
      }
      pg8::StaticOrder S2; S2.init(gr.M, gr.N, gridDim.x, blockIdx.x);
      EpiRes R; R.T = p.out; R.Tin = lnp >= 0 ? p.out : p.x; R.stats_prev = stp; R.g = p.ln_gain + (size_t)(lnp >= 0 ? lnp : 0) * DM; R.b = p.ln_bias + (size_t)(lnp >= 0 ? lnp : 0) * DM;
      R.stats_new = stats + (size_t)(lnp + 1) * MTOK * 2; R.tb = tb; R.scale = scale;
      pg8::gemm_phase(wv, lds, gr, S2, R);
      GSYNC();
    }
  }
  final_ln(wv, p, stats + (size_t)11 * MTOK * 2, p.ln_gain + 11 * DM, p.ln_bias + 11 * DM);
}

extern "C" void kernel_launch(void* const* d_in, const int* in_sizes, int n_in, void* d_out, int out_size, void* d_ws, size_t ws_size, hipStream_t stream) {
  static int grid = 0;
  if (grid == 0) {
    if (n_in != 22 || ws_size < WS_END) { fprintf(stderr, "kernel_launch: unexpected n_in %d / ws_size %zu (need %zu)\n", n_in, ws_size, (size_t)WS_END); grid = -1; return; }
    int dev = 0, cus = 0, per_cu = 0;
    hipGetDevice(&dev); hipDeviceGetAttribute(&cus, hipDeviceAttributeMultiprocessorCount, dev);
    if (hipFuncSetAttribute((const void*)mega_fwd, hipFuncAttributeMaxDynamicSharedMemorySize, LDS_BYTES) != hipSuccess) { fprintf(stderr, "hipFuncSetAttribute failed\n"); grid = -1; return; }
    hipOccupancyMaxActiveBlocksPerMultiprocessor(&per_cu, (const void*)mega_fwd, 512, LDS_BYTES);
    if (per_cu < 1) { fprintf(stderr, "occupancy query says %d blocks/CU\n", per_cu); per_cu = 1; }
    (void)hipGetLastError();
    grid = cus * 1;
  }
  if (grid < 0) return;
  if (hipMemsetAsync((char*)d_ws + WS_BAR, 0, 16384, stream) != hipSuccess) { fprintf(stderr, "memset failed\n"); return; }
  P p{};
  const float** pp = (const float**)&p;
  for (int i = 0; i < 22; ++i) pp[i] = (const float*)d_in[i];
  p.out = (float*)d_out; p.ws = (unsigned char*)d_ws;
  void* args[] = {&p};
  hipError_t e = hipLaunchCooperativeKernel((const void*)mega_fwd, dim3(grid), dim3(512), args, LDS_BYTES, stream);
  if (e != hipSuccess) fprintf(stderr, "cooperative launch failed: %s (grid %d)\n", hipGetErrorString(e), grid);
}
```

Baseline: 10.08 ms.

## Permute weight columns for 16-byte epilogue stores, split compress K, faster sigmoid

```diff
diff --git a/kernel.hip b/kernel.hip
--- a/kernel.hip
+++ b/kernel.hip
@@ -29,13 +29,14 @@
   const float *x, *rel_bias, *ln_gain, *ln_bias, *f1g, *f1u, *f1d, *f2g, *f2u, *f2d, *nsa_win, *nsa_wout, *nsa_pos, *nsa_w1, *nsa_w2,
       *hg_win, *hg_wout, *hg_gain, *hg_lb, *swa_win, *swa_wout, *swa_sinks;
   float* out; unsigned char* ws;
+  int rep_nsa, rep_conv, rep_cmp, rep_misc, rep_down, rep_hg;
 };
 
 DI unsigned pk2(float a, float b) { typedef __bf16 bf2 __attribute__((ext_vector_type(2))); bf2 v; v[0] = (__bf16)a; v[1] = (__bf16)b; return __builtin_bit_cast(unsigned, v); }
 DI bf16_t f2bf(float a) { return __builtin_bit_cast(unsigned short, (__bf16)a); }
 DI float bf2f(bf16_t v) { return __uint_as_float(((unsigned)v) << 16); }
 DI int lane_id_() { int l; asm volatile("v_mbcnt_lo_u32_b32 %0, -1, 0\n\tv_mbcnt_hi_u32_b32 %0, -1, %0" : "=v"(l)); return l; }
-DI float sigmoidf_(float v) { return 1.0f / (1.0f + __expf(-v)); }
+DI float sigmoidf_(float v) { return __builtin_amdgcn_rcpf(1.0f + __builtin_amdgcn_exp2f(-1.4426950408889634f * v)); }
 
 
 #define XB_TMO      128
@@ -204,24 +205,25 @@
 struct EpiUp {
   bf16_t* H; const float* stats; const float* c1; const float* c2;
   DI void operator()(const f32x4 (&acc)[2][2][4][2], const pg8::Unit& u, int wr, int wc, int fr, int fq) const {
-    const int colg = u.pn * 256 + wc * 32 + 4 * fq, hcol = u.pn * 128 + wc * 32 + 4 * fq;
+    const int colg = u.pn * 256 + wc * 32 + 8 * fq, hcol = u.pn * 128 + wc * 32 + 8 * fq;
     f32x4 c1g[2], c2g[2], c1u[2], c2u[2];
 #pragma unroll
-    for (int n = 0; n < 2; ++n) { c1g[n] = *(const f32x4*)(c1 + colg + 16 * n); c2g[n] = *(const f32x4*)(c2 + colg + 16 * n); c1u[n] = *(const f32x4*)(c1 + colg + 128 + 16 * n); c2u[n] = *(const f32x4*)(c2 + colg + 128 + 16 * n); }
+    for (int n = 0; n < 2; ++n) { c1g[n] = *(const f32x4*)(c1 + colg + 4 * n); c2g[n] = *(const f32x4*)(c2 + colg + 4 * n); c1u[n] = *(const f32x4*)(c1 + colg + 128 + 4 * n); c2u[n] = *(const f32x4*)(c2 + colg + 128 + 4 * n); }
 #pragma unroll
     for (int ai = 0; ai < 2; ++ai)
 #pragma unroll
       for (int m = 0; m < 4; ++m) {
         const int row = u.pm * 256 + ai * 128 + wr * 64 + m * 16 + fr; float a, bb, mu, rstd; row_affine(stats, row, a, bb, mu, rstd);
+        u32x4 w;
 #pragma unroll
         for (int n = 0; n < 2; ++n) {
           const f32x4 gv = acc[ai][0][m][n] * a + c1g[n] * bb + c2g[n], uv = acc[ai][1][m][n] * a + c1u[n] * bb + c2u[n];
           float h[4];
 #pragma unroll
           for (int j = 0; j < 4; ++j) h[j] = gv[j] * sigmoidf_(gv[j]) * uv[j];
-          u32x2 w; w.x = pk2(h[0], h[1]); w.y = pk2(h[2], h[3]);
-          *(u32x2*)(H + (size_t)row * DFF + hcol + 16 * n) = w;
+          w[2 * n] = pk2(h[0], h[1]); w[2 * n + 1] = pk2(h[2], h[3]);
         }
+        *(u32x4*)(H + (size_t)row * DFF + hcol) = w;
         asm volatile("" ::: "memory");
       }
   }
@@ -229,12 +231,12 @@
 struct EpiRes {
   float* T; const float* Tin; const float* stats_prev; const float* g; const float* b; float* stats_new; bf16_t* tb; float scale;
   DI void operator()(const f32x4 (&acc)[2][2][4][2], const pg8::Unit& u, int wr, int wc, int fr, int fq) const {
-    const int col0 = u.pn * 256 + wc * 32 + 4 * fq;
+    const int col0 = u.pn * 256 + wc * 32 + 8 * fq;
     f32x4 gv[2][2], bv[2][2];
 #pragma unroll
     for (int bj = 0; bj < 2; ++bj)
 #pragma unroll
-      for (int n = 0; n < 2; ++n) { gv[bj][n] = *(const f32x4*)(g + col0 + bj * 128 + 16 * n); bv[bj][n] = *(const f32x4*)(b + col0 + bj * 128 + 16 * n); }
+      for (int n = 0; n < 2; ++n) { gv[bj][n] = *(const f32x4*)(g + col0 + bj * 128 + 4 * n); bv[bj][n] = *(const f32x4*)(b + col0 + bj * 128 + 4 * n); }
 #pragma unroll
     for (int ai = 0; ai < 2; ++ai)
 #pragma unroll
@@ -242,17 +244,20 @@
         const int row = u.pm * 256 + ai * 128 + wr * 64 + m * 16 + fr; float a, bb, mu, rstd; row_affine(stats_prev, row, a, bb, mu, rstd);
         float rs = 0.f, rq = 0.f;
 #pragma unroll
-        for (int bj = 0; bj < 2; ++bj)
+        for (int bj = 0; bj < 2; ++bj) {
+          u32x4 w;
 #pragma unroll
           for (int n = 0; n < 2; ++n) {
-            const size_t off = (size_t)row * DM + col0 + bj * 128 + 16 * n;
+            const size_t off = (size_t)row * DM + col0 + bj * 128 + 4 * n;
             f32x4 tp = *(const f32x4*)(Tin + off);
             if (stats_prev) tp = (tp - mu) * rstd * gv[bj][n] + bv[bj][n];
             const f32x4 tn = tp * ALPHA + acc[ai][bj][m][n] * scale;
             *(f32x4*)(T + off) = tn;
-            u32x2 w; w.x = pk2(tn[0], tn[1]); w.y = pk2(tn[2], tn[3]); *(u32x2*)(tb + off) = w;
+            w[2 * n] = pk2(tn[0], tn[1]); w[2 * n + 1] = pk2(tn[2], tn[3]);
             rs += tn[0] + tn[1] + tn[2] + tn[3]; rq += tn[0] * tn[0] + tn[1] * tn[1] + tn[2] * tn[2] + tn[3] * tn[3];
           }
+          *(u32x4*)(tb + (size_t)row * DM + col0 + bj * 128) = w;
+        }
         rs += __shfl_xor(rs, 16); rs += __shfl_xor(rs, 32); rq += __shfl_xor(rq, 16); rq += __shfl_xor(rq, 32);
         if (fq == 0) { atomicAdd(stats_new + 2 * row, rs); atomicAdd(stats_new + 2 * row + 1, rq); }
         asm volatile("" ::: "memory");
@@ -264,31 +269,37 @@
   bf16_t *hq, *hk, *hv, *hg; _Float16* hlf;
   template <int SECT>
   DI void body(const f32x4 (&acc)[2][2][4][2], const pg8::Unit& u, int wr, int wc, int fr, int fq) const {
-    const int col0 = u.pn * 256 + wc * 32 + 4 * fq;
+    const int col0 = u.pn * 256 + wc * 32 + 8 * fq;
 #pragma unroll
     for (int ai = 0; ai < 2; ++ai)
 #pragma unroll
       for (int m = 0; m < 4; ++m) {
         const int row = u.pm * 256 + ai * 128 + wr * 64 + m * 16 + fr; float a, bb, mu, rstd; row_affine(stats, row, a, bb, mu, rstd);
 #pragma unroll
-        for (int bj = 0; bj < 2; ++bj)
-#pragma unroll
-          for (int n = 0; n < 2; ++n) {
-            const int col = col0 + bj * 128 + 16 * n;
-            const f32x4 v = acc[ai][bj][m][n] * a + (*(const f32x4*)(c1 + col)) * bb + *(const f32x4*)(c2 + col);
-            if (SECT < 0) { u32x2 w; w.x = pk2(v[0], v[1]); w.y = pk2(v[2], v[3]); *(u32x2*)(h + (size_t)row * ld + col) = w; }
-            else {
-              const int cc = col & 1023; const size_t off = (size_t)row * 1024 + cc;
-              if (SECT == 0 || SECT == 3) { u32x2 w; w.x = pk2(v[0] * sigmoidf_(v[0]), v[1] * sigmoidf_(v[1])); w.y = pk2(v[2] * sigmoidf_(v[2]), v[3] * sigmoidf_(v[3])); *(u32x2*)((SECT == 0 ? hq : hg) + off) = w; }
-              else if (SECT == 1) {
-                const f32x4 lb = *(const f32x4*)(lbv + cc); float kk[4]; typedef _Float16 h4 __attribute__((ext_vector_type(4))); h4 lf;
-#pragma unroll
-                for (int j = 0; j < 4; ++j) { kk[j] = (1.0f - lb[j]) / (1.0f + __expf(v[j])); lf[j] = (_Float16)__logf(1.0f - kk[j]); }
-                u32x2 w; w.x = pk2(kk[0], kk[1]); w.y = pk2(kk[2], kk[3]); *(u32x2*)(hk + off) = w; *(h4*)(hlf + off) = lf;
-              }
-              else { u32x2 w; w.x = pk2(v[0], v[1]); w.y = pk2(v[2], v[3]); *(u32x2*)(hv + off) = w; }
+        for (int bj = 0; bj < 2; ++bj) {
+          const int col = col0 + bj * 128;
+          f32x4 v[2];
+#pragma unroll
+          for (int n = 0; n < 2; ++n) v[n] = acc[ai][bj][m][n] * a + (*(const f32x4*)(c1 + col + 4 * n)) * bb + *(const f32x4*)(c2 + col + 4 * n);
+          if (SECT < 0) { u32x4 w; w[0] = pk2(v[0][0], v[0][1]); w[1] = pk2(v[0][2], v[0][3]); w[2] = pk2(v[1][0], v[1][1]); w[3] = pk2(v[1][2], v[1][3]); *(u32x4*)(h + (size_t)row * ld + col) = w; }
+          else {
+            const int cc = col & 1023; const size_t off = (size_t)row * 1024 + cc;
+            if (SECT == 0 || SECT == 3) { u32x4 w;
+#pragma unroll
+              for (int n = 0; n < 2; ++n) { w[2 * n] = pk2(v[n][0] * sigmoidf_(v[n][0]), v[n][1] * sigmoidf_(v[n][1])); w[2 * n + 1] = pk2(v[n][2] * sigmoidf_(v[n][2]), v[n][3] * sigmoidf_(v[n][3])); }
+              *(u32x4*)((SECT == 0 ? hq : hg) + off) = w; }
+            else if (SECT == 1) {
+              typedef _Float16 h8 __attribute__((ext_vector_type(8))); h8 lf; u32x4 w;
+#pragma unroll
+              for (int n = 0; n < 2; ++n) { const f32x4 lb = *(const f32x4*)(lbv + cc + 4 * n); float kk[4];
+#pragma unroll
+                for (int j = 0; j < 4; ++j) { kk[j] = (1.0f - lb[j]) * __builtin_amdgcn_rcpf(1.0f + __builtin_amdgcn_exp2f(1.4426950408889634f * v[n][j])); lf[4 * n + j] = (_Float16)__logf(1.0f - kk[j]); }
+                w[2 * n] = pk2(kk[0], kk[1]); w[2 * n + 1] = pk2(kk[2], kk[3]); }
+              *(u32x4*)(hk + off) = w; *(h8*)(hlf + off) = lf;
             }
+            else { u32x4 w; w[0] = pk2(v[0][0], v[0][1]); w[1] = pk2(v[0][2], v[0][3]); w[2] = pk2(v[1][0], v[1][1]); w[3] = pk2(v[1][2], v[1][3]); *(u32x4*)(hv + off) = w; }
           }
+        }
         asm volatile("" ::: "memory");
       }
   }
@@ -299,7 +310,7 @@
   }
 };
 
-DI void conv_strip(int wv, LAS unsigned char* lds, const float* src, int ldn, int K, int n0, int nvalid, bf16_t* dst, int dstrow0, const float* g, const float* b, float* c1, float* c2) {
+DI void conv_strip(int wv, LAS unsigned char* lds, const float* src, int ldn, int K, int n0, int nvalid, bf16_t* dst, int dstrow0, const float* g, const float* b, float* c1, float* c2, bool perm = true) {
   LAS bf16_t* tile = (LAS bf16_t*)lds;
   LAS float* red = (LAS float*)(lds + 64 * 72 * 2);
   int tid_ = wv * 64 + lane_id_(); asm volatile("" : "+v"(tid_)); const int tid = tid_, kr = tid >> 4, nc = (tid & 15) * 4;
@@ -315,7 +326,8 @@
 #pragma unroll
       for (int j = 0; j < 4; ++j) { const bf16_t v = f2bf(w[rr][j] * gk); tile[(nc + j) * 72 + kr + rr * 32] = v; s1[j] += bf2f(v); s2[j] += bk * w[rr][j]; } }
     __syncthreads();
-    { const int n = tid >> 3, kc = (tid & 7) * 8; *(u32x4*)(dst + (size_t)(dstrow0 + n) * K + k0 + kc) = *(const LAS u32x4*)(tile + n * 72 + kc); }
+    { const int n = tid >> 3, kc = (tid & 7) * 8; const int cc = n & 31, slot = (n & 32) + (perm ? 16 * ((cc >> 2) & 1) + 4 * (cc >> 3) + (cc & 3) : cc);
+      *(u32x4*)(dst + (size_t)(dstrow0 + slot) * K + k0 + kc) = *(const LAS u32x4*)(tile + n * 72 + kc); }
   }
   if (c1) {
     __syncthreads();
@@ -360,8 +372,8 @@
     } else {
       const int s = j - 208 - nin - 16;
       if (s < 4) { const int kv = s >> 1, st = s & 1; float* pb = (float*)(ws + C_POSB) + kv * 256;
-        conv_strip(wv, lds, p.nsa_w1 + ((size_t)slot * 2 + kv) * 2048 * 128, 128, 2048, st * 64, 128, (bf16_t*)(ws + W_W1T) + (size_t)kv * 128 * 2048, st * 64, nullptr, p.nsa_pos + ((size_t)slot * 2 + kv) * 2048, pb + 128, pb); }
-      else { const int kv = s - 4; conv_strip(wv, lds, p.nsa_w2 + ((size_t)slot * 2 + kv) * 128 * 64, 64, 128, 0, 64, (bf16_t*)(ws + W_W2T) + (size_t)kv * 64 * 128, 0, nullptr, nullptr, nullptr, nullptr); }
+        conv_strip(wv, lds, p.nsa_w1 + ((size_t)slot * 2 + kv) * 2048 * 128, 128, 2048, st * 64, 128, (bf16_t*)(ws + W_W1T) + (size_t)kv * 128 * 2048, st * 64, nullptr, p.nsa_pos + ((size_t)slot * 2 + kv) * 2048, pb + 128, pb, false); }
+      else { const int kv = s - 4; conv_strip(wv, lds, p.nsa_w2 + ((size_t)slot * 2 + kv) * 128 * 64, 64, 128, 0, 64, (bf16_t*)(ws + W_W2T) + (size_t)kv * 64 * 128, 0, nullptr, nullptr, nullptr, nullptr, false); }
     }
   }
 }
@@ -497,10 +509,12 @@
 
 DI void nsa_compress_phase(int wv, const P& p, LAS unsigned char* lds) {
   const bf16_t* hb = (const bf16_t*)(p.ws + WS_BIG); const int ld = 2816;
-  int tid_ = wv * 64 + lane_id_(); asm volatile("" : "+v"(tid_)); const int tid = tid_, wid = tid >> 6, lane = tid & 63, fr = lane & 15, fq = lane >> 4;
-  LAS bf16_t* hid = (LAS bf16_t*)lds + wid * 16 * 136;
-  for (int base = blockIdx.x * 8; base < 1024; base += gridDim.x * 8) {
-    const int task = base + wid;
+  int tid_ = wv * 64 + lane_id_(); asm volatile("" : "+v"(tid_)); const int tid = tid_, wid = wv, lane = tid & 63, fr = lane & 15, fq = lane >> 4;
+  const int pw = wid & 3, half = wid >> 2;
+  LAS bf16_t* hid = (LAS bf16_t*)lds + pw * 16 * 136;
+  LAS f32x4* part = (LAS f32x4*)(lds + 32768) + pw * 8 * 64;
+  for (int base = blockIdx.x * 4; base < 1024; base += gridDim.x * 4) {
+    const int task = base + pw;
     const int kv = task >> 9, b = (task >> 6) & 7, g = (task >> 4) & 3, n0 = (task & 15) * 16;
     const bf16_t* w1t = (const bf16_t*)(p.ws + W_W1T) + (size_t)kv * 128 * 2048; const bf16_t* w2t = (const bf16_t*)(p.ws + W_W2T) + (size_t)kv * 64 * 128;
     const float* posb = (const float*)(p.ws + C_POSB) + kv * 256;
@@ -509,7 +523,8 @@
     f32x4 acc[8];
 #pragma unroll
     for (int i = 0; i < 8; ++i) acc[i] = (f32x4){0.f, 0.f, 0.f, 0.f};
-    for (int l = 0; l < 32; ++l) {
+#pragma unroll 2
+    for (int l = 16 * half; l < 16 * half + 16; ++l) {
 #pragma unroll
       for (int dk = 0; dk < 2; ++dk) {
         const bf16x8 af = *(const bf16x8*)(hb + (size_t)(b * SEQ + 16 * n + l) * ld + colb + dk * 32 + fq * 8);
@@ -517,24 +532,33 @@
         for (int nt = 0; nt < 8; ++nt) { const bf16x8 bfr = *(const bf16x8*)(w1t + (size_t)(nt * 16 + fr) * 2048 + l * 64 + dk * 32 + fq * 8); acc[nt] = MFMA16(af, bfr, acc[nt]); }
       }
     }
-#pragma unroll
-    for (int nt = 0; nt < 8; ++nt) { const float pbv = posb[nt * 16 + fr];
-#pragma unroll
-      for (int j = 0; j < 4; ++j) { const float v = acc[nt][j] + pbv; const float u = 0.7978845608028654f * (v + 0.044715f * v * v * v); const float th = 1.0f - 2.0f / (1.0f + __expf(2.0f * u));
-        hid[(4 * fq + j) * 136 + nt * 16 + fr] = f2bf(0.5f * v * (1.0f + th)); } }
-    __syncthreads();
-    f32x4 o[4];
-#pragma unroll
-    for (int i = 0; i < 4; ++i) o[i] = (f32x4){0.f, 0.f, 0.f, 0.f};
-#pragma unroll
-    for (int ks = 0; ks < 4; ++ks) { const bf16x8 af = *(const LAS bf16x8*)(hid + fr * 136 + ks * 32 + fq * 8);
-#pragma unroll
-      for (int nt = 0; nt < 4; ++nt) { const bf16x8 bfr = *(const bf16x8*)(w2t + (size_t)(nt * 16 + fr) * 128 + ks * 32 + fq * 8); o[nt] = MFMA16(af, bfr, o[nt]); } }
-    bf16_t* dst = (bf16_t*)(p.ws + (kv ? WS_VC : WS_KC)) + (size_t)((b * 4 + g) * 256) * 64;
-#pragma unroll
-    for (int nt = 0; nt < 4; ++nt)
-#pragma unroll
-      for (int j = 0; j < 4; ++j) { const int nn = n0 + 4 * fq + j; dst[(size_t)nn * 64 + nt * 16 + fr] = nn > 254 ? (bf16_t)0 : f2bf(o[nt][j]); }
+    if (half) {
+#pragma unroll
+      for (int nt = 0; nt < 8; ++nt) part[nt * 64 + lane] = acc[nt];
+    }
+    __syncthreads();
+    if (!half) {
+#pragma unroll
+      for (int nt = 0; nt < 8; ++nt) { const float pbv = posb[nt * 16 + fr]; const f32x4 o2 = part[nt * 64 + lane];
+#pragma unroll
+        for (int j = 0; j < 4; ++j) { const float v = acc[nt][j] + o2[j] + pbv; const float u = 0.7978845608028654f * (v + 0.044715f * v * v * v); const float th = 1.0f - 2.0f * __builtin_amdgcn_rcpf(1.0f + __expf(2.0f * u));
+          hid[(4 * fq + j) * 136 + nt * 16 + fr] = f2bf(0.5f * v * (1.0f + th)); } }
+    }
+    __syncthreads();
+    if (!half) {
+      f32x4 o[4];
+#pragma unroll
+      for (int i = 0; i < 4; ++i) o[i] = (f32x4){0.f, 0.f, 0.f, 0.f};
+#pragma unroll
+      for (int ks = 0; ks < 4; ++ks) { const bf16x8 af = *(const LAS bf16x8*)(hid + fr * 136 + ks * 32 + fq * 8);
+#pragma unroll
+        for (int nt = 0; nt < 4; ++nt) { const bf16x8 bfr = *(const bf16x8*)(w2t + (size_t)(nt * 16 + fr) * 128 + ks * 32 + fq * 8); o[nt] = MFMA16(af, bfr, o[nt]); } }
+      bf16_t* dst = (bf16_t*)(p.ws + (kv ? WS_VC : WS_KC)) + (size_t)((b * 4 + g) * 256) * 64;
+#pragma unroll
+      for (int nt = 0; nt < 4; ++nt)
+#pragma unroll
+        for (int j = 0; j < 4; ++j) { const int nn = n0 + 4 * fq + j; dst[(size_t)nn * 64 + nt * 16 + fr] = nn > 254 ? (bf16_t)0 : f2bf(o[nt][j]); }
+    }
     __syncthreads();
   }
 }
@@ -702,10 +726,10 @@
   }
 }
 constexpr size_t HG_Q = WS_BIG, HG_K = WS_BIG + 64 * MiB, HG_V = WS_BIG + 128 * MiB, HG_G = WS_BIG + 192 * MiB, HG_LF = WS_BIG + 256 * MiB;
-DI void hgrn_scan_phase(int wv, const P& p, LAS unsigned char* lds) {
+DI void hgrn_scan_phase(int wv, const P& p, LAS unsigned char* lds, float* sumsq) {
   const bf16_t* hq = (const bf16_t*)(p.ws + HG_Q); const bf16_t* hk = (const bf16_t*)(p.ws + HG_K); const bf16_t* hv = (const bf16_t*)(p.ws + HG_V);
   const _Float16* hlf = (const _Float16*)(p.ws + HG_LF);
-  bf16_t* oraw = (bf16_t*)(p.ws + WS_TB); float* sumsq = (float*)(p.ws + WS_SUMSQ);
+  bf16_t* oraw = (bf16_t*)(p.ws + WS_TB);
   LAS bf16_t* Q = (LAS bf16_t*)lds; LAS bf16_t* Kr = (LAS bf16_t*)(lds + 17408); LAS float* BC = (LAS float*)(lds + 34816); LAS bf16_t* KDT = (LAS bf16_t*)(lds + 68608);
   LAS bf16_t* VT = (LAS bf16_t*)(lds + 87040); LAS bf16_t* ST = (LAS bf16_t*)(lds + 91648); LAS bf16_t* AB = (LAS bf16_t*)(lds + 100352);
   LAS float* SEG = (LAS float*)(lds + 109568); LAS float* DEC = (LAS float*)(lds + 111616); LAS _Float16* LF = (LAS _Float16*)(lds + 112128);
@@ -836,6 +860,12 @@
     *(u32x4*)(ob + e) = w;
   }
 }
+#define REP_NSA 1
+#define REP_CONV 1
+#define REP_CMP 1
+#define REP_MISC 1
+#define REP_DOWN 1
+#define REP_HG 1
 #ifndef SKIP_MIXERS
 #define SKIP_MIXERS 0
 #endif
@@ -854,7 +884,7 @@
   bf16_t* tb = (bf16_t*)(ws + WS_TB); bf16_t* Hb = (bf16_t*)(ws + WS_BIG); bf16_t* ob = (bf16_t*)(ws + WS_O);
   init_phase(wv, p);
   for (int L = 0; L < 4; ++L) {
-    convert_phase(wv, p, L, lds);
+    for (int rep = 0; rep < p.rep_conv; ++rep) convert_phase(wv, p, L, lds);
     if (L == 0) grid.sync(); else GSYNC();
     const int kind = L % 3, slot = L / 3;
     for (int s = 0; s < 3; ++s) {
@@ -877,23 +907,15 @@
         GSYNC();
 #if !SKIP_MIXERS
         if (kind == 0) {
-#ifndef NO_CMP
-          nsa_compress_phase(wv, p, lds);
-#endif
+          for (int rep = 0; rep < p.rep_cmp; ++rep) nsa_compress_phase(wv, p, lds);
           GSYNC();
-#ifndef NO_NSA
-          nsa_attn_phase(wv, p, lds);
-#endif
+          for (int rep = 0; rep < p.rep_nsa; ++rep) { if (rep) GSYNC(); nsa_attn_phase(wv, p, lds); }
         }
         else if (kind == 1) {
-#ifndef NO_HGRN
-          hgrn_scan_phase(wv, p, lds);
-#endif
+          for (int rep = p.rep_hg - 1; rep >= 0; --rep) hgrn_scan_phase(wv, p, lds, (float*)(ws + (rep ? WS_KC : WS_SUMSQ)));
           GSYNC(); hgrn_norm_phase(wv, p, slot); }
         else {
-#ifndef NO_SWA
-          swa_attn_phase(wv, p, slot, lds);
-#endif
+          for (int rep = 0; rep < p.rep_misc; ++rep) swa_attn_phase(wv, p, slot, lds);
         }
 #endif
         GSYNC();
@@ -902,8 +924,12 @@
       pg8::StaticOrder S2; S2.init(gr.M, gr.N, gridDim.x, blockIdx.x);
       EpiRes R; R.T = p.out; R.Tin = lnp >= 0 ? p.out : p.x; R.stats_prev = stp; R.g = p.ln_gain + (size_t)(lnp >= 0 ? lnp : 0) * DM; R.b = p.ln_bias + (size_t)(lnp >= 0 ? lnp : 0) * DM;
       R.stats_new = stats + (size_t)(lnp + 1) * MTOK * 2; R.tb = tb; R.scale = scale;
-      pg8::gemm_phase(wv, lds, gr, S2, R);
-      GSYNC();
+      for (int rep = (s != 1 ? p.rep_down : 1) - 1; rep >= 0; --rep) {
+        if (rep) { R.T = (float*)(ws + WS_BIG + 192 * MiB); R.tb = (bf16_t*)(ws + WS_O); R.stats_new = (float*)(ws + WS_KC); }
+        else { R.T = p.out; R.tb = tb; R.stats_new = stats + (size_t)(lnp + 1) * MTOK * 2; }
+        pg8::gemm_phase(wv, lds, gr, S2, R);
+        GSYNC();
+      }
     }
   }
   final_ln(wv, p, stats + (size_t)11 * MTOK * 2, p.ln_gain + 11 * DM, p.ln_bias + 11 * DM);
@@ -927,6 +953,7 @@
   const float** pp = (const float**)&p;
   for (int i = 0; i < 22; ++i) pp[i] = (const float*)d_in[i];
   p.out = (float*)d_out; p.ws = (unsigned char*)d_ws;
+  p.rep_nsa = REP_NSA; p.rep_conv = REP_CONV; p.rep_cmp = REP_CMP; p.rep_misc = REP_MISC; p.rep_down = REP_DOWN; p.rep_hg = REP_HG;
   void* args[] = {&p};
   hipError_t e = hipLaunchCooperativeKernel((const void*)mega_fwd, dim3(grid), dim3(512), args, LDS_BYTES, stream);
   if (e != hipSuccess) fprintf(stderr, "cooperative launch failed: %s (grid %d)\n", hipGetErrorString(e), grid);
```

Result: faster. 9.456 ms (-6.1%).
